# Performance work log

Hardware: AMD Instinct MI355X
Metric: run time of the kernel (lower is better)

## Reference

```python
"""Hybrid streaming encoder trunk: one inference step, DEPTH=2 layers of parallel head groups.

Each layer: x <- x + W_out( concat[ A(h) * silu(gA), B(h) * silu(gB), C(h) * silu(gC) ] ),
where h = RMSNorm(x) and a single combined input projection W_in produces every
branch input (q/k/v/gates) as a partition of its output columns:
  A: chunk-band attention (own chunk + 8 previous chunks of CHUNK=64 frames) with a learned
     per-head bias indexed by clipped relative distance (no rotary; A has its own scheme)
  B: short gated conv  B * conv_w3( C * h_in ), depthwise width-3 causal convolution
  C: differential attention  (softmax(Q1K1) - lambda softmax(Q2K2)) V, per-head RMSNorm,
     scaled by (1 - lambda_init), partial rotary (theta 500000) on the first quarter of each
     q/k map's dims, block-causal chunk mask over the whole past
A final RMSNorm follows the last layer.

Inputs:
  x_prompt   (BATCH, SEQ, D_MODEL)         first frames of new streams, positions 0..SEQ-1
  x_sample   (DEC_BATCH, DEC_SEQ, D_MODEL) next frames of running streams, positions PAST_LEN..
  cache_a_k, cache_a_v (DEPTH, DEC_BATCH, A_WIN, A_HEADS, HEAD_DIM), A_WIN = min(8*CHUNK, PAST_LEN)
  state_conv (DEPTH, DEC_BATCH, CONV_WIDTH-1, B_WIDTH)   last conv input rows (C*h_in)
  cache_c_k  (DEPTH, DEC_BATCH, PAST_LEN, C_HEADS, 2, C_QK_DIM)   rotated keys of both maps
  cache_c_v  (DEPTH, DEC_BATCH, PAST_LEN, C_HEADS, C_V_DIM)
  weights: norm_g (DEPTH, D_MODEL), w_in (DEPTH, D_MODEL, D_IN_PROJ), w_out (DEPTH, D_MIX, D_MODEL),
    rel_bias (DEPTH, A_HEADS, 2*REL_CLIP+1), conv_w (DEPTH, CONV_WIDTH, B_WIDTH),
    lam_q1/lam_k1/lam_q2/lam_k2 (DEPTH, C_QK_DIM), subln_g (DEPTH, C_V_DIM), final_g (D_MODEL,)

Returns the tuple:
  y_prompt (BATCH, SEQ, D_MODEL), y_sample (DEC_BATCH, DEC_SEQ, D_MODEL),
  new_a_k_prompt, new_a_v_prompt (DEPTH, BATCH, min(8*CHUNK, SEQ), A_HEADS, HEAD_DIM),
  new_conv_prompt (DEPTH, BATCH, CONV_WIDTH-1, B_WIDTH),
  new_c_k_prompt (DEPTH, BATCH, SEQ, C_HEADS, 2, C_QK_DIM),
  new_c_v_prompt (DEPTH, BATCH, SEQ, C_HEADS, C_V_DIM),
  new_a_k_sample, new_a_v_sample (DEPTH, DEC_BATCH, DEC_SEQ, A_HEADS, HEAD_DIM),
  new_conv_sample (DEPTH, DEC_BATCH, CONV_WIDTH-1, B_WIDTH),
  new_c_k_sample (DEPTH, DEC_BATCH, DEC_SEQ, C_HEADS, 2, C_QK_DIM),
  new_c_v_sample (DEPTH, DEC_BATCH, DEC_SEQ, C_HEADS, C_V_DIM)
"""
import math
import jax
import jax.numpy as jnp
from jax import lax
import numpy as np

D_MODEL = 1024
BATCH = 1
SEQ = 16384
DEPTH = 2
DEC_BATCH = 16
DEC_SEQ = 16
PAST_LEN = 4096

CHUNK = 64
D_MIX = 1024
HEAD_DIM = 64
A_HEADS = 8
A_PREV_CHUNKS = 8
REL_CLIP = 128
B_WIDTH = 256
CONV_WIDTH = 3
C_HEADS = 4
C_QK_DIM = 32
C_V_DIM = 64
C_WIDTH = 256
ROPE_DIMS = 8
ROPE_THETA = 500000.0
Q_BLOCK = 128
NORM_EPS = 1e-6
SUBLN_EPS = 1e-5
SPLITS = (512, 512, 512, 512, 256, 256, 256, 256, 256, 256, 256, 256)
D_IN_PROJ = 4096


def rmsnorm(x, g, eps=NORM_EPS):
    xf = x.astype(jnp.float32)
    y = xf * lax.rsqrt(jnp.mean(xf * xf, axis=-1, keepdims=True) + eps)
    return (y * g.astype(jnp.float32)).astype(x.dtype)


def split_projection(h, w_in):
    z = jnp.einsum('bsd,de->bse', h, w_in)
    bounds = np.cumsum(np.array(SPLITS))[:-1].tolist()
    return jnp.split(z, bounds, axis=-1)


def partial_rope(x, pos):
    half = ROPE_DIMS // 2
    inv_freq = ROPE_THETA ** (-jnp.arange(half, dtype=jnp.float32) * (2.0 / ROPE_DIMS))
    ang = pos.astype(jnp.float32)[:, None] * inv_freq[None, :]
    cos = jnp.cos(ang)[:, None, None, :]
    sin = jnp.sin(ang)[:, None, None, :]
    xr = x[..., :ROPE_DIMS].astype(jnp.float32)
    x1, x2 = xr[..., :half], xr[..., half:]
    rot = jnp.concatenate([x1 * cos - x2 * sin, x2 * cos + x1 * sin], axis=-1).astype(x.dtype)
    return jnp.concatenate([rot, x[..., ROPE_DIMS:]], axis=-1)


def rel_bias_lookup(table, dist):
    idx = jnp.clip(dist, -REL_CLIP, REL_CLIP) + REL_CLIP
    return table.astype(jnp.float32)[:, idx]


def band_attention_prompt(q, k, v, rel_bias):
    B, S, H, Dh = q.shape
    nc = S // CHUNK
    band = (A_PREV_CHUNKS + 1) * CHUNK
    pad = ((0, 0), (A_PREV_CHUNKS * CHUNK, 0), (0, 0), (0, 0))
    kp = jnp.pad(k, pad).reshape(B, nc + A_PREV_CHUNKS, CHUNK, H, Dh)
    vp = jnp.pad(v, pad).reshape(B, nc + A_PREV_CHUNKS, CHUNK, H, Dh)
    kb = jnp.concatenate([kp[:, j:j + nc] for j in range(A_PREV_CHUNKS + 1)], axis=2)
    vb = jnp.concatenate([vp[:, j:j + nc] for j in range(A_PREV_CHUNKS + 1)], axis=2)
    qc = q.reshape(B, nc, CHUNK, H, Dh)
    s = jnp.einsum('bcqhd,bckhd->bchqk', qc, kb).astype(jnp.float32) * (Dh ** -0.5)
    r = jnp.arange(band)
    dist = jnp.arange(CHUNK)[:, None] + A_PREV_CHUNKS * CHUNK - r[None, :]
    s = s + rel_bias_lookup(rel_bias, dist)[None, None]
    key_pos = jnp.arange(nc)[:, None] * CHUNK - A_PREV_CHUNKS * CHUNK + r[None, :]
    s = jnp.where((key_pos >= 0)[None, :, None, None, :], s, -jnp.inf)
    p = jax.nn.softmax(s, axis=-1).astype(v.dtype)
    o = jnp.einsum('bchqk,bckhd->bcqhd', p, vb)
    return o.reshape(B, S, H * Dh)


def band_attention_sample(q, k, v, cache_k, cache_v, rel_bias):
    B, T, H, Dh = q.shape
    W = cache_k.shape[1]
    kk = jnp.concatenate([cache_k, k], axis=1)
    vv = jnp.concatenate([cache_v, v], axis=1)
    s = jnp.einsum('bqhd,bkhd->bhqk', q, kk).astype(jnp.float32) * (Dh ** -0.5)
    dist = jnp.arange(T)[:, None] + W - jnp.arange(W + T)[None, :]
    s = s + rel_bias_lookup(rel_bias, dist)[None]
    p = jax.nn.softmax(s, axis=-1).astype(v.dtype)
    o = jnp.einsum('bhqk,bkhd->bqhd', p, vv)
    return o.reshape(B, T, H * Dh)


def causal_conv(up, w, T):
    out = up[:, 0:T] * w[0]
    for j in range(1, CONV_WIDTH):
        out = out + up[:, j:j + T] * w[j]
    return out


def diff_lambda(lq1, lk1, lq2, lk2, lam_init):
    f = lambda a: a.astype(jnp.float32)
    return jnp.exp(jnp.sum(f(lq1) * f(lk1))) - jnp.exp(jnp.sum(f(lq2) * f(lk2))) + lam_init


def diff_combine(s, lam, v):
    p = jax.nn.softmax(s, axis=-1)
    a = p[:, :, 0] - lam * p[:, :, 1]
    return jnp.einsum('bhqk,bkhe->bqhe', a.astype(v.dtype), v)


def diff_attention_prompt(q, k, v, lam):
    B, S, H, _, d = q.shape
    nb = S // Q_BLOCK
    q_blocks = jnp.moveaxis(q.reshape(B, nb, Q_BLOCK, H, 2, d), 1, 0)
    key_chunk = jnp.arange(S) // CHUNK

    def one_block(args):
        qb, bi = args
        q_chunk = (bi * Q_BLOCK + jnp.arange(Q_BLOCK)) // CHUNK
        s = jnp.einsum('bqhmd,bkhmd->bhmqk', qb, k).astype(jnp.float32) * (d ** -0.5)
        s = jnp.where((key_chunk[None, :] <= q_chunk[:, None])[None, None, None], s, -jnp.inf)
        return diff_combine(s, lam, v)

    o = lax.map(one_block, (q_blocks, jnp.arange(nb)))
    return jnp.moveaxis(o, 0, 1).reshape(B, S, H, -1)


def diff_attention_sample(q, k, v, cache_k, cache_v, lam):
    d = q.shape[-1]
    kk = jnp.concatenate([cache_k, k], axis=1)
    vv = jnp.concatenate([cache_v, v], axis=1)
    s = jnp.einsum('bqhmd,bkhmd->bhmqk', q, kk).astype(jnp.float32) * (d ** -0.5)
    return diff_combine(s, lam, vv)


def merge_branches(o_a, a_g, o_b, b_g, o_c, c_g, w_out):
    y = jnp.concatenate([o_a * jax.nn.silu(a_g), o_b * jax.nn.silu(b_g), o_c * jax.nn.silu(c_g)], axis=-1)
    return jnp.einsum('bse,ed->bsd', y, w_out)


def prompt_layer(x, g, w_in, w_out, rel_bias, conv_w, subln_g, lam, lam_init):
    B, S, _ = x.shape
    h = rmsnorm(x, g)
    a_q, a_k, a_v, a_g, b_b, b_c, b_h, b_g, c_q, c_k, c_v, c_g = split_projection(h, w_in)
    k = a_k.reshape(B, S, A_HEADS, HEAD_DIM)
    v = a_v.reshape(B, S, A_HEADS, HEAD_DIM)
    o_a = band_attention_prompt(a_q.reshape(B, S, A_HEADS, HEAD_DIM), k, v, rel_bias)
    keep = min(A_PREV_CHUNKS * CHUNK, S)
    up = jnp.pad(b_c * b_h, ((0, 0), (CONV_WIDTH - 1, 0), (0, 0)))
    o_b = b_b * causal_conv(up, conv_w, S)
    pos = jnp.arange(S)
    cq = partial_rope(c_q.reshape(B, S, C_HEADS, 2, C_QK_DIM), pos)
    ck = partial_rope(c_k.reshape(B, S, C_HEADS, 2, C_QK_DIM), pos)
    cv = c_v.reshape(B, S, C_HEADS, C_V_DIM)
    o = diff_attention_prompt(cq, ck, cv, lam)
    o_c = (rmsnorm(o, subln_g, SUBLN_EPS) * (1.0 - lam_init)).reshape(B, S, C_WIDTH)
    y = x + merge_branches(o_a, a_g, o_b, b_g, o_c, c_g, w_out)
    return y, (k[:, S - keep:], v[:, S - keep:], up[:, -(CONV_WIDTH - 1):], ck, cv)


def sample_layer(x, ca_k, ca_v, c_conv, cc_k, cc_v, g, w_in, w_out, rel_bias, conv_w, subln_g, lam, lam_init):
    B, T, _ = x.shape
    past = cc_k.shape[1]
    h = rmsnorm(x, g)
    a_q, a_k, a_v, a_g, b_b, b_c, b_h, b_g, c_q, c_k, c_v, c_g = split_projection(h, w_in)
    k = a_k.reshape(B, T, A_HEADS, HEAD_DIM)
    v = a_v.reshape(B, T, A_HEADS, HEAD_DIM)
    o_a = band_attention_sample(a_q.reshape(B, T, A_HEADS, HEAD_DIM), k, v, ca_k, ca_v, rel_bias)
    up = jnp.concatenate([c_conv, b_c * b_h], axis=1)
    o_b = b_b * causal_conv(up, conv_w, T)
    pos = past + jnp.arange(T)
    cq = partial_rope(c_q.reshape(B, T, C_HEADS, 2, C_QK_DIM), pos)
    ck = partial_rope(c_k.reshape(B, T, C_HEADS, 2, C_QK_DIM), pos)
    cv = c_v.reshape(B, T, C_HEADS, C_V_DIM)
    o = diff_attention_sample(cq, ck, cv, cc_k, cc_v, lam)
    o_c = (rmsnorm(o, subln_g, SUBLN_EPS) * (1.0 - lam_init)).reshape(B, T, C_WIDTH)
    y = x + merge_branches(o_a, a_g, o_b, b_g, o_c, c_g, w_out)
    return y, (k, v, up[:, -(CONV_WIDTH - 1):], ck, cv)


def setup_inputs(seed: int = 0) -> dict:
    key = jax.random.key(seed)
    ks = jax.random.split(key, 20)
    a_win = min(A_PREV_CHUNKS * CHUNK, PAST_LEN)

    def nrm(k, shape, scale=1.0):
        return scale * jax.random.normal(k, shape, dtype=jnp.float32)

    return {
        'x_prompt': nrm(ks[0], (BATCH, SEQ, D_MODEL)),
        'x_sample': nrm(ks[1], (DEC_BATCH, DEC_SEQ, D_MODEL)),
        'cache_a_k': nrm(ks[2], (DEPTH, DEC_BATCH, a_win, A_HEADS, HEAD_DIM)),
        'cache_a_v': nrm(ks[3], (DEPTH, DEC_BATCH, a_win, A_HEADS, HEAD_DIM)),
        'state_conv': nrm(ks[4], (DEPTH, DEC_BATCH, CONV_WIDTH - 1, B_WIDTH)),
        'cache_c_k': nrm(ks[5], (DEPTH, DEC_BATCH, PAST_LEN, C_HEADS, 2, C_QK_DIM)),
        'cache_c_v': nrm(ks[6], (DEPTH, DEC_BATCH, PAST_LEN, C_HEADS, C_V_DIM)),
        'norm_g': 1.0 + nrm(ks[7], (DEPTH, D_MODEL), 0.05),
        'w_in': nrm(ks[8], (DEPTH, D_MODEL, D_IN_PROJ), D_MODEL ** -0.5),
        'w_out': nrm(ks[9], (DEPTH, D_MIX, D_MODEL), D_MIX ** -0.5),
        'rel_bias': nrm(ks[10], (DEPTH, A_HEADS, 2 * REL_CLIP + 1), 0.2),
        'conv_w': nrm(ks[11], (DEPTH, CONV_WIDTH, B_WIDTH), CONV_WIDTH ** -0.5),
        'lam_q1': nrm(ks[12], (DEPTH, C_QK_DIM), 0.1),
        'lam_k1': nrm(ks[13], (DEPTH, C_QK_DIM), 0.1),
        'lam_q2': nrm(ks[14], (DEPTH, C_QK_DIM), 0.1),
        'lam_k2': nrm(ks[15], (DEPTH, C_QK_DIM), 0.1),
        'subln_g': 1.0 + nrm(ks[16], (DEPTH, C_V_DIM), 0.05),
        'final_g': 1.0 + nrm(ks[17], (D_MODEL,), 0.05),
    }


def reference(x_prompt, x_sample, cache_a_k, cache_a_v, state_conv, cache_c_k, cache_c_v,
              norm_g, w_in, w_out, rel_bias, conv_w, lam_q1, lam_k1, lam_q2, lam_k2, subln_g, final_g):
    xp, xs = x_prompt, x_sample
    p_ak, p_av, p_conv, p_ck, p_cv = [], [], [], [], []
    s_ak, s_av, s_conv, s_ck, s_cv = [], [], [], [], []
    for l in range(DEPTH):
        lam_init = 0.8 - 0.6 * math.exp(-0.3 * l)
        lam = diff_lambda(lam_q1[l], lam_k1[l], lam_q2[l], lam_k2[l], lam_init)
        xp, (ak, av, cs, ck, cv) = prompt_layer(xp, norm_g[l], w_in[l], w_out[l], rel_bias[l],
                                                conv_w[l], subln_g[l], lam, lam_init)
        p_ak.append(ak); p_av.append(av); p_conv.append(cs); p_ck.append(ck); p_cv.append(cv)
        xs, (ak, av, cs, ck, cv) = sample_layer(xs, cache_a_k[l], cache_a_v[l], state_conv[l],
                                                cache_c_k[l], cache_c_v[l], norm_g[l], w_in[l], w_out[l],
                                                rel_bias[l], conv_w[l], subln_g[l], lam, lam_init)
        s_ak.append(ak); s_av.append(av); s_conv.append(cs); s_ck.append(ck); s_cv.append(cv)
    y_prompt = rmsnorm(xp, final_g)
    y_sample = rmsnorm(xs, final_g)
    return (y_prompt, y_sample,
            jnp.stack(p_ak), jnp.stack(p_av), jnp.stack(p_conv), jnp.stack(p_ck), jnp.stack(p_cv),
            jnp.stack(s_ak), jnp.stack(s_av), jnp.stack(s_conv), jnp.stack(s_ck), jnp.stack(s_cv))
```

## Files before the change

### kernel.hip

```cpp
#include <hip/hip_runtime.h>
#include <hip/hip_cooperative_groups.h>
#include <cstdio>
#include <cstdint>
namespace cg = cooperative_groups;
namespace pg8 {
#define PG8_LAS __attribute__((address_space(3)))
typedef unsigned short bf16_t;
typedef short bf16x8 __attribute__((ext_vector_type(8)));
typedef float f32x4 __attribute__((ext_vector_type(4)));
typedef unsigned u32x4 __attribute__((ext_vector_type(4)));
constexpr int BM = 256, BK = 64, HALF = 128, HTB = HALF * BK * 2  , STAGE_BYTES = 8 * HTB, NXCD = 8, WGM = 8;

__host__ __device__ __forceinline__ int lds_byte(int r, int c) { const int st = (r >> 4) * 2 + (c >> 5), rr = r & 15, cc = c & 31, ob = rr * 64 + cc * 2; return st * 1024 + (ob ^ (((ob >> 9) & 1) << 5)); }
__host__ __device__ __forceinline__ void stage_rc(int b, int& R, int& C) { const int st = b / 1024, sb = b % 1024, swz = sb ^ (((sb >> 9) & 1) << 5); R = (st >> 1) * 16 + swz / 64; C = (st & 1) * 32 + (swz % 64) / 2; }
__host__ __device__ __forceinline__ int perm32(int rho) { const int n = rho >> 4, i = rho & 15; return 8 * (i >> 2) + 4 * n + (i & 3); }

struct Unit { int pm, pn; };
struct Gemm { const bf16_t* A; const bf16_t* Bt; int M, N, K; };

struct StaticOrder {
    int nM, nN, nwg, G, c;
    __host__ __device__ void init(int M, int N, int G_, int c_) { nM = M / BM; nN = N / BM; nwg = nM * nN; G = G_; c = c_; }
    __host__ __device__ bool next(int i, Unit& u) const {
        const long L = (long)i * G + c; if (L >= nwg) return false;
        int wgid = (int)L; { const int q = nwg / NXCD, r = nwg % NXCD, xcd = wgid % NXCD, off = wgid / NXCD; wgid = (xcd < r ? xcd * (q + 1) : r * (q + 1) + (xcd - r) * q) + off; }
        const int nig = WGM * nN, gid = wgid / nig, fm = gid * WGM, gsz = (nM - fm) < WGM ? (nM - fm) : WGM;
        u.pm = fm + ((wgid % nig) % gsz); u.pn = (wgid % nig) / gsz; return true;
    }
    __device__ __forceinline__ void a_ready(const Unit&) const {}
    __device__ __forceinline__ void done(const Unit&) const {}
};
struct OneUnit {
    int pm, pn;
    __host__ __device__ bool next(int i, Unit& u) const { if (i) return false; u.pm = pm; u.pn = pn; return true; }
    __device__ __forceinline__ void a_ready(const Unit&) const {}
    __device__ __forceinline__ void done(const Unit&) const {}
};
__device__ __forceinline__ unsigned cvt_pk_bf16(float lo, float hi) { unsigned r; asm volatile("v_cvt_pk_bf16_f32 %0, %1, %2" : "=v"(r) : "v"(lo), "v"(hi)); return r; }
typedef float f32x2 __attribute__((ext_vector_type(2)));
constexpr float LOG2E = 1.4426950408889634f;
constexpr float SC_QA = 0.125f * LOG2E;
constexpr float SC_QC = 0.17677669529663687f * LOG2E;
constexpr int ZLD = 4096, MROWS = 16640, NPROMPT = 16384;
constexpr size_t WSO_MiB = 1u << 20;
constexpr size_t WSO_PANEL = 512 * 4  , WSO_CTL = 0, WSO_SSQ1 = 16384 * 4, WSO_SSQ2 = (16384 + 32768) * 4, WSO_SSQ0 = 1 * WSO_MiB, WSO_ROPE = 2 * WSO_MiB, WSO_WIN = 4 * WSO_MiB, WSO_WOUT = 20 * WSO_MiB, WSO_XB = 24 * WSO_MiB,
                 WSO_YMIX = 60 * WSO_MiB, WSO_X1 = 96 * WSO_MiB, WSO_Z = 164 * WSO_MiB, WSO_END = 296 * WSO_MiB;
constexpr size_t OO_Y = 0, OO_AKP = 17039360, OO_AVP = OO_AKP + 524288, OO_CONVP = OO_AVP + 524288, OO_CKP = OO_CONVP + 1024, OO_CVP = OO_CKP + 8388608,
                 OO_AKS = OO_CVP + 8388608, OO_AVS = OO_AKS + 262144, OO_CONVS = OO_AVS + 262144, OO_CKS = OO_CONVS + 16384, OO_CVS = OO_CKS + 131072, OO_END = OO_CVS + 131072;
__device__ __forceinline__ float silu_f(float x) { return x * __builtin_amdgcn_rcpf(1.0f + __builtin_amdgcn_exp2f(-x * LOG2E)); }
struct EpiIn {
    static constexpr bool PERM = true, AFTER_DRAIN = false;
    unsigned char* ws; float* out; int l;
    __device__ __forceinline__ void operator()(const f32x4 (&acc)[2][2][4][2], const Unit& u, int wr, int wc, int fr, int fq) const {
        const int pn = u.pn, pm = u.pm;
        bf16_t* Z = (bf16_t*)(ws + WSO_Z); const float* ssq = (const float*)(ws + (l == 0 ? WSO_SSQ0 : WSO_SSQ1)); const float* rope = (const float*)(ws + WSO_ROPE);
        float* o_ak_p = out + OO_AKP + (size_t)l * 262144; float* o_av_p = out + OO_AVP + (size_t)l * 262144; float* o_ak_s = out + OO_AKS + (size_t)l * 131072; float* o_av_s = out + OO_AVS + (size_t)l * 131072;
        float* o_ck_p = out + OO_CKP + (size_t)l * 4194304; float* o_cv_p = out + OO_CVP + (size_t)l * 4194304; float* o_ck_s = out + OO_CKS + (size_t)l * 65536; float* o_cv_s = out + OO_CVS + (size_t)l * 65536;
        const int rowl = wr * 64 + fr;
        const int colb = pn * BM + wc * 32 + 8 * fq;
        const bool rope_tile = (pn == 12 || pn == 13);
        const bool do_rope = rope_tile && fq == 0;
        const float sc = (pn < 2) ? SC_QA : (pn == 12 ? SC_QC : 1.f);
        const bool do_silu = (pn == 6 || pn == 7 || pn == 11 || pn == 15);
        float* ob = nullptr; int old = 0, ocol0 = 0;
        if (pn >= 2 && pn <= 5) { old = 512; ocol0 = (pn >= 4) ? 1024 : 512;
            if (pm == 64) ob = (pn >= 4) ? o_av_s : o_ak_s; else if (pm >= 62) ob = ((pn >= 4) ? o_av_p : o_ak_p) + (size_t)(pm - 62) * 256 * 512; }
        else if (pn == 13 || pn == 14) { old = 256; ocol0 = (pn == 13) ? 3328 : 3584;
            if (pm == 64) ob = (pn == 13) ? o_ck_s : o_cv_s; else ob = ((pn == 13) ? o_ck_p : o_cv_p) + (size_t)pm * 256 * 256; }
#pragma unroll
        for (int ai = 0; ai < 2; ++ai)
#pragma unroll
            for (int m = 0; m < 4; ++m) {
                const int rl = rowl + ai * HALF + m * 16, row = pm * BM + rl;
                const float rs = __builtin_amdgcn_rsqf(ssq[row] * (1.0f / 1024.0f) + 1e-6f);
                f32x4 rc = {1.f, 1.f, 1.f, 1.f}, rsn = {0.f, 0.f, 0.f, 0.f};
                if (do_rope) { rc = *(const f32x4*)(rope + (size_t)row * 8); rsn = *(const f32x4*)(rope + (size_t)row * 8 + 4); }
#pragma unroll
                for (int bj = 0; bj < 2; ++bj) {
                    f32x4 v0 = acc[ai][bj][m][0] * rs, v1 = acc[ai][bj][m][1] * rs;
                    const int col = colb + bj * HALF;
                    if (rope_tile) { const f32x4 a = v0 * rc - v1 * rsn, b = v1 * rc + v0 * rsn; v0 = a; v1 = b; }
                    if (ob) { float* op = ob + (size_t)rl * old + (col - ocol0); *(f32x4*)op = v0; *(f32x4*)(op + 4) = v1; }
                    if (do_silu) { v0 = (f32x4){silu_f(v0[0]), silu_f(v0[1]), silu_f(v0[2]), silu_f(v0[3])}; v1 = (f32x4){silu_f(v1[0]), silu_f(v1[1]), silu_f(v1[2]), silu_f(v1[3])}; }
                    v0 = v0 * sc; v1 = v1 * sc;
                    u32x4 w; w.x = cvt_pk_bf16(v0[0], v0[1]); w.y = cvt_pk_bf16(v0[2], v0[3]); w.z = cvt_pk_bf16(v1[0], v1[1]); w.w = cvt_pk_bf16(v1[2], v1[3]);
                    *(u32x4*)(Z + (size_t)row * ZLD + col) = w;
                }
                asm volatile("" ::: "memory");
            }
    }
};
struct EpiOut {
    static constexpr bool PERM = true, AFTER_DRAIN = false;
    unsigned char* ws; const float* x_p; const float* x_s; int l; const float* fg; float* yout;
    __device__ __forceinline__ void operator()(f32x4 (&acc)[2][2][4][2], const Unit& u, int wr, int wc, int fr, int fq) const {
        const int pm = u.pm; const int colb = u.pn * BM + wc * 32 + 8 * fq;
        float* X1 = (float*)(ws + WSO_X1) + (size_t)pm * BM * 1024; bf16_t* XB = (bf16_t*)(ws + WSO_XB) + (size_t)pm * BM * 1024; float* ssq = (float*)(ws + (l == 0 ? WSO_SSQ1 : WSO_SSQ2)) + pm * BM;
        const float* res = (l == 0) ? ((pm == 64) ? x_s : x_p + (size_t)pm * BM * 1024) : X1;
        const unsigned off0 = (unsigned)(wr * 64 + fr) * 1024u + (unsigned)colb;
        const bool fuse = (l == 1 && pm < 64);
#pragma unroll
        for (int ai = 0; ai < 2; ++ai)
#pragma unroll
            for (int m = 0; m < 4; ++m) {
                const unsigned offr = off0 + (unsigned)(ai * HALF + m * 16) * 1024u; float q = 0.f;
#pragma unroll
                for (int bj = 0; bj < 2; ++bj) { const unsigned off = offr + bj * HALF;
                    const f32x4 v0 = acc[ai][bj][m][0] + *(const f32x4*)(res + off), v1 = acc[ai][bj][m][1] + *(const f32x4*)(res + off + 4);
                    if (fuse) { acc[ai][bj][m][0] = v0; acc[ai][bj][m][1] = v1; }
                    else {
                        *(f32x4*)(X1 + off) = v0; *(f32x4*)(X1 + off + 4) = v1;
                        u32x4 w; w.x = cvt_pk_bf16(v0[0], v0[1]); w.y = cvt_pk_bf16(v0[2], v0[3]); w.z = cvt_pk_bf16(v1[0], v1[1]); w.w = cvt_pk_bf16(v1[2], v1[3]);
                        *(u32x4*)(XB + off) = w; }
                    q += (v0[0] * v0[0] + v0[1] * v0[1]) + (v0[2] * v0[2] + v0[3] * v0[3]) + (v1[0] * v1[0] + v1[1] * v1[1]) + (v1[2] * v1[2] + v1[3] * v1[3]);
                    asm volatile("" ::: "memory"); }
                q += __shfl_xor(q, 16); q += __shfl_xor(q, 32);
                if (fq == 0) atomicAdd(ssq + (wr * 64 + fr + ai * HALF + m * 16), q);
                asm volatile("" ::: "memory");
            }
        if (fuse) {
            unsigned* cnt = (unsigned*)(ws + WSO_PANEL) + 64 * pm;
            asm volatile("s_waitcnt vmcnt(0)" ::: "memory");
            if (__builtin_amdgcn_readfirstlane(fr + 16 * fq) == (fr + 16 * fq)) __hip_atomic_fetch_add(cnt, 1u, __ATOMIC_RELAXED, __HIP_MEMORY_SCOPE_AGENT);
            unsigned spins = 0;
            while (__hip_atomic_load(cnt, __ATOMIC_RELAXED, __HIP_MEMORY_SCOPE_AGENT) < 32u) { __builtin_amdgcn_s_sleep(2); if (++spins > (1u << 22)) break; }
            float* yo = yout + (size_t)pm * BM * 1024;
#pragma unroll
            for (int ai = 0; ai < 2; ++ai)
#pragma unroll
                for (int m = 0; m < 4; ++m) {
                    const int rl = wr * 64 + fr + ai * HALF + m * 16;
                    const float sq = __hip_atomic_load(ssq + rl, __ATOMIC_RELAXED, __HIP_MEMORY_SCOPE_AGENT);
                    const float rs = __builtin_amdgcn_rsqf(sq * (1.0f / 1024.0f) + 1e-6f);
                    const unsigned offr = off0 + (unsigned)(ai * HALF + m * 16) * 1024u;
#pragma unroll
                    for (int bj = 0; bj < 2; ++bj) {
                        const f32x4 g0 = *(const f32x4*)(fg + colb + bj * HALF), g1 = *(const f32x4*)(fg + colb + bj * HALF + 4);
                        *(f32x4*)(yo + offr + bj * HALF) = acc[ai][bj][m][0] * rs * g0; *(f32x4*)(yo + offr + bj * HALF + 4) = acc[ai][bj][m][1] * rs * g1;
                        asm volatile("" ::: "memory"); }
                }
        }
    }
};
template <class Epi, class Sched, bool ALIGN_EPI = false, bool SP2 = false>
__device__ __forceinline__ void gemm_phase(PG8_LAS unsigned char* lds, const Gemm g, const Sched& S, const Epi& E) {
    int tid_ = threadIdx.x; asm volatile("" : "+v"(tid_));
    const int tid = tid_, wid = __builtin_amdgcn_readfirstlane(tid >> 6), lane = tid & 63, wr = wid >> 2, wc = wid & 3, fr = lane & 15, fq = lane >> 4;
    const int K = g.K, nt = K / BK;
    unsigned voffA[2], voffB[2];
#pragma unroll
    for (int i = 0; i < 2; ++i) { int R, C; stage_rc(tid * 16 + i * 8192, R, C); const int Rb = Epi::PERM ? ((R & ~31) + perm32(R & 31)) : R;
        voffA[i] = (unsigned)(R * K + C) * 2u; voffB[i] = (unsigned)(Rb * K + C) * 2u; }
    const size_t kstep = (size_t)(BK * 2);
    const size_t hstep = (size_t)HALF * K * 2;
    const size_t tstep = 2 * hstep;
    const unsigned ldsw = (unsigned)wid * 1024u;
    const int aoff = lds_byte(wr * 64 + fr, fq * 8), boff = lds_byte(wc * 32 + fr, fq * 8);
#define PG8_SA(b, h) (((b) * 2 + (h)) * HTB)
#define PG8_SB(b, h) ((4 + (b) * 2 + (h)) * HTB)
#define PG8_STAGE(bufoff, gbase, voff) do { _Pragma("unroll") for (int _i = 0; _i < 2; ++_i) \
        __builtin_amdgcn_global_load_lds((const unsigned*)((const char*)(gbase) + (voff)[_i]), (PG8_LAS unsigned*)(lds + (bufoff) + ldsw + _i * 8192), 16, 0, 0); } while (0)
#define PG8_LDA(dst, b, h) do { _Pragma("unroll") for (int m = 0; m < 4; ++m) _Pragma("unroll") for (int k = 0; k < 2; ++k) dst[m][k] = *(const PG8_LAS bf16x8*)(lds + PG8_SA(b, h) + aoff + m * 2048 + k * 1024); } while (0)
#define PG8_LDB(dst, b, h) do { _Pragma("unroll") for (int n = 0; n < 2; ++n) _Pragma("unroll") for (int k = 0; k < 2; ++k) dst[n][k] = *(const PG8_LAS bf16x8*)(lds + PG8_SB(b, h) + boff + n * 2048 + k * 1024); } while (0)
#define PG8_MMA(ai, bj, At, Bt) do { __builtin_amdgcn_s_setprio(1); _Pragma("unroll") for (int m = 0; m < 4; ++m) _Pragma("unroll") for (int n = 0; n < 2; ++n) _Pragma("unroll") for (int k = 0; k < 2; ++k) \
        acc[ai][bj][m][n] = __builtin_amdgcn_mfma_f32_16x16x32_bf16(Bt[n][k], At[m][k], acc[ai][bj][m][n], 0, 0, 0); __builtin_amdgcn_s_setprio(0); } while (0)
#define PG8_WAIT_V(n) asm volatile("s_waitcnt vmcnt(" #n ")" ::: "memory")
#define PG8_WAIT_L(n) asm volatile("s_waitcnt lgkmcnt(" #n ")" ::: "memory")
#define PG8_BAR __builtin_amdgcn_s_barrier()
#define PG8_SCHED __builtin_amdgcn_sched_barrier(0)
    Unit cur, nxt; int ui = 0;
    if (!S.next(0, cur)) return;
    f32x4 acc[2][2][4][2];
#pragma unroll
    for (int a = 0; a < 2; ++a)
#pragma unroll
        for (int b = 0; b < 2; ++b)
#pragma unroll
            for (int m = 0; m < 4; ++m)
#pragma unroll
                for (int n = 0; n < 2; ++n) acc[a][b][m][n] = (f32x4){0.f, 0.f, 0.f, 0.f};
    bf16x8 At[4][2], B0[2][2], B1[2][2];
    const char* cA = (const char*)g.A + (size_t)cur.pm * tstep; const char* cB = (const char*)g.Bt + (size_t)cur.pn * tstep;
    S.a_ready(cur);
    if constexpr (SP2) {
        PG8_STAGE(PG8_SB(0, 0), cB, voffB); PG8_STAGE(PG8_SB(0, 1), cB + hstep, voffB); PG8_STAGE(PG8_SA(0, 0), cA, voffA); PG8_STAGE(PG8_SA(0, 1), cA + hstep, voffA);
        if (wr == 1) PG8_BAR;
        PG8_WAIT_V(2); PG8_BAR;
        PG8_STAGE(PG8_SB(1, 0), cB + kstep, voffB); PG8_STAGE(PG8_SA(1, 0), cA + kstep, voffA); PG8_STAGE(PG8_SB(1, 1), cB + hstep + kstep, voffB);
        PG8_WAIT_V(6); PG8_BAR;
    } else {
        PG8_STAGE(PG8_SB(0, 0), cB, voffB); PG8_STAGE(PG8_SA(0, 0), cA, voffA); PG8_STAGE(PG8_SB(0, 1), cB + hstep, voffB); PG8_STAGE(PG8_SA(0, 1), cA + hstep, voffA);
        if (wr == 1) PG8_BAR;
        PG8_WAIT_V(4); PG8_BAR;
        PG8_STAGE(PG8_SB(1, 0), cB + kstep, voffB); PG8_STAGE(PG8_SA(1, 0), cA + kstep, voffA); PG8_STAGE(PG8_SB(1, 1), cB + hstep + kstep, voffB);
        PG8_WAIT_V(6); PG8_BAR;
    }
    for (;;) {
        const bool has_next = S.next(ui + 1, nxt);
        const char* nA = has_next ? (const char*)g.A + (size_t)nxt.pm * tstep : cA; const char* nB = has_next ? (const char*)g.Bt + (size_t)nxt.pn * tstep : cB;
        for (int t = 0; t < nt; t += 2) {
            const bool last = (t == nt - 2);
            const char* a1 = cA + (size_t)(t + 1) * kstep;
            const char* a2 = last ? nA : cA + (size_t)(t + 2) * kstep; const char* b2 = last ? nB : cB + (size_t)(t + 2) * kstep;
            const char* a3 = a2 + kstep; const char* b3 = b2 + kstep;
            if (last && has_next) S.a_ready(nxt);
            if constexpr (SP2) {
            PG8_LDB(B0, 0, 0); PG8_LDB(B1, 0, 1); PG8_SCHED; PG8_LDA(At, 0, 0); PG8_STAGE(PG8_SA(1, 1), a1 + hstep, voffA);
            PG8_WAIT_V(8); PG8_WAIT_L(0); PG8_BAR; PG8_MMA(0, 0, At, B0); PG8_MMA(0, 1, At, B1); PG8_BAR; PG8_SCHED;
            PG8_LDA(At, 0, 1); PG8_STAGE(PG8_SB(0, 0), b2, voffB); PG8_STAGE(PG8_SB(0, 1), b2 + hstep, voffB); PG8_STAGE(PG8_SA(0, 0), a2, voffA);
            PG8_WAIT_V(8); PG8_WAIT_L(0); PG8_BAR; PG8_MMA(1, 0, At, B0); PG8_MMA(1, 1, At, B1); PG8_BAR; PG8_SCHED;
            PG8_LDB(B0, 1, 0); PG8_LDB(B1, 1, 1); PG8_SCHED; PG8_LDA(At, 1, 0); PG8_STAGE(PG8_SA(0, 1), a2 + hstep, voffA);
            PG8_WAIT_V(8); PG8_WAIT_L(0); PG8_BAR; PG8_MMA(0, 0, At, B0); PG8_MMA(0, 1, At, B1); PG8_BAR; PG8_SCHED;
            PG8_LDA(At, 1, 1); PG8_STAGE(PG8_SB(1, 0), b3, voffB); PG8_STAGE(PG8_SB(1, 1), b3 + hstep, voffB); PG8_STAGE(PG8_SA(1, 0), a3, voffA);
            PG8_WAIT_V(8); PG8_WAIT_L(0); PG8_BAR; PG8_MMA(1, 0, At, B0); PG8_MMA(1, 1, At, B1); PG8_BAR; PG8_SCHED;
            } else {
            PG8_LDB(B0, 0, 0); PG8_SCHED; PG8_LDA(At, 0, 0); PG8_STAGE(PG8_SA(1, 1), a1 + hstep, voffA);
            PG8_WAIT_L(8); PG8_BAR; PG8_WAIT_L(0); PG8_MMA(0, 0, At, B0); PG8_BAR; PG8_SCHED;
            PG8_LDB(B1, 0, 1); PG8_STAGE(PG8_SB(0, 0), b2, voffB);
            PG8_BAR; PG8_WAIT_L(0); PG8_MMA(0, 1, At, B1); PG8_BAR;
            PG8_LDA(At, 0, 1); PG8_STAGE(PG8_SA(0, 0), a2, voffA);
            PG8_BAR; PG8_WAIT_L(0); PG8_MMA(1, 0, At, B0); PG8_BAR; PG8_SCHED;
            PG8_STAGE(PG8_SB(0, 1), b2 + hstep, voffB);
            PG8_WAIT_V(6); PG8_BAR; PG8_MMA(1, 1, At, B1); PG8_BAR;
            PG8_LDB(B0, 1, 0); PG8_SCHED; PG8_LDA(At, 1, 0); PG8_STAGE(PG8_SA(0, 1), a2 + hstep, voffA);
            PG8_WAIT_L(8); PG8_BAR; PG8_WAIT_L(0); PG8_MMA(0, 0, At, B0); PG8_BAR; PG8_SCHED;
            PG8_LDB(B1, 1, 1); PG8_STAGE(PG8_SB(1, 0), b3, voffB);
            PG8_BAR; PG8_WAIT_L(0); PG8_MMA(0, 1, At, B1); PG8_BAR;
            PG8_LDA(At, 1, 1); PG8_STAGE(PG8_SA(1, 0), a3, voffA);
            PG8_BAR; PG8_WAIT_L(0); PG8_MMA(1, 0, At, B0); PG8_BAR; PG8_SCHED;
            PG8_STAGE(PG8_SB(1, 1), b3 + hstep, voffB);
            PG8_WAIT_V(6); PG8_BAR; PG8_MMA(1, 1, At, B1); PG8_BAR;
            }
        }
        if constexpr (ALIGN_EPI) { if (wr == 0) PG8_BAR; }
        if constexpr (!Epi::AFTER_DRAIN) { E(acc, cur, wr, wc, fr, fq); S.done(cur); }
        if (!has_next) break;
#pragma unroll
        for (int a = 0; a < 2; ++a)
#pragma unroll
            for (int b = 0; b < 2; ++b)
#pragma unroll
                for (int m = 0; m < 4; ++m)
#pragma unroll
                    for (int n = 0; n < 2; ++n) acc[a][b][m][n] = (f32x4){0.f, 0.f, 0.f, 0.f};
        cur = nxt; cA = nA; cB = nB; ++ui;
        if constexpr (ALIGN_EPI) { if (wr == 1) PG8_BAR; }
    }
    PG8_WAIT_V(0);
    if constexpr (!ALIGN_EPI) { if (wr == 0) PG8_BAR; }
    PG8_BAR;
    if constexpr (Epi::AFTER_DRAIN) { E.fused(acc, cur, wr, wc, fr, fq, lds, wid, lane); S.done(cur); }
#undef PG8_SA
#undef PG8_SB
#undef PG8_STAGE
#undef PG8_LDA
#undef PG8_LDB
#undef PG8_MMA
#undef PG8_WAIT_V
#undef PG8_WAIT_L
#undef PG8_BAR
#undef PG8_SCHED
}
}
#define LAS __attribute__((address_space(3)))
typedef unsigned short bf16_t;
typedef LAS unsigned char* ldsp;
typedef short bf16x8 __attribute__((ext_vector_type(8)));
typedef short s16x4 __attribute__((ext_vector_type(4)));
typedef float f32x16 __attribute__((ext_vector_type(16)));
typedef float f32x4 __attribute__((ext_vector_type(4)));
typedef float f32x2 __attribute__((ext_vector_type(2)));
typedef unsigned u32x4 __attribute__((ext_vector_type(4)));
typedef unsigned u32x2 __attribute__((ext_vector_type(2)));
typedef __bf16 bf16x2_t __attribute__((ext_vector_type(2)));
using pg8::ZLD; using pg8::MROWS; using pg8::NPROMPT; using pg8::LOG2E;
__device__ __forceinline__ int crow(int r, int hi) { return (r & 3) + 8 * (r >> 2) + 4 * hi; }
__device__ __forceinline__ unsigned cvtpk(float lo, float hi) { f32x2 v = {lo, hi}; bf16x2_t b = __builtin_convertvector(v, bf16x2_t); return __builtin_bit_cast(unsigned, b); }
__device__ __forceinline__ float bf_lo(unsigned w) { return __uint_as_float(w << 16); }
__device__ __forceinline__ float bf_hi(unsigned w) { return __uint_as_float(w & 0xffff0000u); }
__device__ __forceinline__ float xhalf_max(float m) { auto rr = __builtin_amdgcn_permlane32_swap(__float_as_uint(m), __float_as_uint(m), false, false); return fmaxf(__uint_as_float(rr[0]), __uint_as_float(rr[1])); }
__device__ __forceinline__ float xhalf_sum(float m) { auto rr = __builtin_amdgcn_permlane32_swap(__float_as_uint(m), __float_as_uint(m), false, false); return __uint_as_float(rr[0]) + __uint_as_float(rr[1]); }
__device__ __forceinline__ s16x4 vtr(ldsp p) { typedef short v4i16_t __attribute__((ext_vector_type(4))); return __builtin_bit_cast(s16x4, __builtin_amdgcn_ds_read_tr16_b64_v4i16((LAS v4i16_t*)p)); }
__device__ __forceinline__ float max3f(float a, float b, float c) { float r; asm("v_max3_f32 %0, %1, %2, %3" : "=v"(r) : "v"(a), "v"(b), "v"(c)); return r; }
__device__ __forceinline__ float max2f(float a, float b) { float r; asm("v_max_f32_e32 %0, %1, %2" : "=v"(r) : "v"(a), "v"(b)); return r; }
__device__ __forceinline__ float sum8_s(float acc, float a, float b, float c, float d, float e, float f, float g, float h) {
    asm("s_nop 0\n\tv_add_f32_e32 %0, %0, %1\n\tv_add_f32_e32 %0, %0, %2\n\tv_add_f32_e32 %0, %0, %3\n\tv_add_f32_e32 %0, %0, %4\n\tv_add_f32_e32 %0, %0, %5\n\tv_add_f32_e32 %0, %0, %6\n\tv_add_f32_e32 %0, %0, %7\n\tv_add_f32_e32 %0, %0, %8"
        : "+v"(acc) : "v"(a), "v"(b), "v"(c), "v"(d), "v"(e), "v"(f), "v"(g), "v"(h));
    return acc; }
__device__ __forceinline__ float sum4_s(float acc, float a, float b, float c, float d) {
    asm("s_nop 0\n\tv_add_f32_e32 %0, %0, %1\n\tv_add_f32_e32 %0, %0, %2\n\tv_add_f32_e32 %0, %0, %3\n\tv_add_f32_e32 %0, %0, %4" : "+v"(acc) : "v"(a), "v"(b), "v"(c), "v"(d));
    return acc; }
__device__ __forceinline__ float fadd_s(float a, float b) { float r; asm("v_add_f32_e32 %0, %1, %2" : "=v"(r) : "v"(a), "v"(b)); return r; }
#define MFMA32(a, b, c) __builtin_amdgcn_mfma_f32_32x32x16_bf16((a), (b), (c), 0, 0, 0)

constexpr int KPITCH = 144, KT_BYTES = 64 * KPITCH, VT_BYTES = 8192, TILE_BYTES = KT_BYTES + VT_BYTES, BUF_BYTES = 2 * TILE_BYTES;
constexpr int COMB_OFF = 2 * BUF_BYTES, COMB_WAVE = 17408, TAB_OFF = COMB_OFF + 4 * COMB_WAVE, MISC_OFF = TAB_OFF + 1040, LDS_BYTES = 147456;
static_assert(MISC_OFF + 64 <= LDS_BYTES, "LDS map");
constexpr float NEG_BIG = -1.0e30f, THR = 8.0f;
struct AU {
    const bf16_t* q; int nq; int nt, ntc; const float* kc; const float* vc; int cp; const bf16_t* kz; const bf16_t* vz; int lastv; int nqg;
    int tlo0, thi0, tlo1, thi1; int qpos0, kpos0; const bf16_t* gate; bf16_t* y;
};
#ifndef ATTN_INL
#define ATTN_INL __forceinline__
#endif
template <int MODE  >
__device__ ATTN_INL void attn_unit(const AU& d, ldsp lds, float lam, float oml, const float* subg) {
    constexpr int NMAP = MODE == 0 ? 2 : 1, NSTEP = MODE == 0 ? 2 : 4;
    int tid_ = threadIdx.x; asm volatile("" : "+v"(tid_));
    const int tid = tid_, lane = tid & 63, wid = __builtin_amdgcn_readfirstlane(tid >> 6), qg = wid & 3, ks = wid >> 2, r32 = lane & 31, hi = lane >> 5;
    const int tlo = (qg >> 1) ? d.tlo1 : d.tlo0; int thi = (qg >> 1) ? d.thi1 : d.thi0; if (qg >= d.nqg) thi = -1;
    const LAS float* tab = (const LAS float*)(lds + TAB_OFF);
    bf16x8 qf[NMAP][NSTEP];
    { int qrow = 32 * qg + r32; if (qrow >= d.nq) qrow = d.nq - 1;
      const bf16_t* qp = d.q + (size_t)qrow * ZLD;
#pragma unroll
      for (int mp = 0; mp < NMAP; ++mp)
#pragma unroll
          for (int st = 0; st < NSTEP; ++st) qf[mp][st] = *(const bf16x8*)(qp + mp * 32 + st * 16 + hi * 8); }
    f32x16 O[NMAP][2]; float mref[NMAP], lsum[NMAP];
#pragma unroll
    for (int mp = 0; mp < NMAP; ++mp) { mref[mp] = 0.f; lsum[mp] = 0.f;
#pragma unroll
        for (int db = 0; db < 2; ++db)
#pragma unroll
            for (int i = 0; i < 16; ++i) O[mp][db][i] = 0.f; }
    const int lrow = tid >> 3, lch = tid & 7;
    const int kwoff = lrow * KPITCH + lch * 16, vwoff = (lch >> 2) * 4096 + lrow * 64 + (lch & 3) * 16;
    const int kroff = r32 * KPITCH + hi * 16;
    const int vroff = (4 * hi + ((lane & 15) >> 2)) * 64 + ((lane >> 4) & 1) * 32 + (lane & 3) * 8;
    u32x4 stK[2], stV[2];
    const int nit = (d.nt + 1) >> 1; bool started = false;
#define AT_ISSUE(IT) do { _Pragma("unroll") for (int i_ = 0; i_ < 2; ++i_) { const int t_ = 2 * (IT) + i_; if (t_ < d.nt && t_ >= d.ntc) { int r_ = lrow; if (t_ == d.nt - 1 && r_ >= d.lastv) r_ = d.lastv - 1; \
        const size_t off_ = ((size_t)(t_ - d.ntc) * 64 + r_) * ZLD + lch * 8; stK[i_] = *(const u32x4*)(d.kz + off_); stV[i_] = *(const u32x4*)(d.vz + off_); } } } while (0)
#define AT_WRITE(IT, BUF) do { _Pragma("unroll") for (int i_ = 0; i_ < 2; ++i_) { const int t_ = 2 * (IT) + i_; if (t_ < d.nt) { u32x4 kk_, vv_; if (t_ >= d.ntc) { kk_ = stK[i_]; vv_ = stV[i_]; } else { \
        const size_t off_ = ((size_t)t_ * 64 + lrow) * d.cp + lch * 8; const f32x4 a_ = *(const f32x4*)(d.kc + off_), b_ = *(const f32x4*)(d.kc + off_ + 4), c_ = *(const f32x4*)(d.vc + off_), e_ = *(const f32x4*)(d.vc + off_ + 4); \
        kk_ = (u32x4){cvtpk(a_[0], a_[1]), cvtpk(a_[2], a_[3]), cvtpk(b_[0], b_[1]), cvtpk(b_[2], b_[3])}; vv_ = (u32x4){cvtpk(c_[0], c_[1]), cvtpk(c_[2], c_[3]), cvtpk(e_[0], e_[1]), cvtpk(e_[2], e_[3])}; } \
        *(LAS u32x4*)((BUF) + i_ * TILE_BYTES + kwoff) = kk_; *(LAS u32x4*)((BUF) + i_ * TILE_BYTES + KT_BYTES + vwoff) = vv_; } } } while (0)
    AT_ISSUE(0);
    for (int it = 0; it < nit; ++it) {
        const ldsp buf = lds + (it & 1) * BUF_BYTES;
        AT_WRITE(it, buf);
        __builtin_amdgcn_s_waitcnt(0);
        __syncthreads();
        if (it + 1 < nit) AT_ISSUE(it + 1);
        const int t = 2 * it + ks;
        if (t >= tlo && t <= thi) {
            const ldsp Kt = buf + ks * TILE_BYTES, Vt = Kt + KT_BYTES;
            const int valid = (t == d.nt - 1) ? d.lastv : 64;
            f32x16 S0[NMAP], S1[NMAP];
#define AT_QK(MP) do { f32x16 negm_; _Pragma("unroll") for (int i = 0; i < 16; ++i) negm_[i] = -mref[MP]; \
                _Pragma("unroll") for (int st = 0; st < NSTEP; ++st) { \
                    const bf16x8 a0_ = *(const LAS bf16x8*)(Kt + kroff + ((MP) * 32 + st * 16) * 2); \
                    const bf16x8 a1_ = *(const LAS bf16x8*)(Kt + kroff + 32 * KPITCH + ((MP) * 32 + st * 16) * 2); \
                    if (st == 0) { S0[MP] = MFMA32(a0_, qf[MP][st], negm_); S1[MP] = MFMA32(a1_, qf[MP][st], negm_); } \
                    else { S0[MP] = MFMA32(a0_, qf[MP][st], S0[MP]); S1[MP] = MFMA32(a1_, qf[MP][st], S1[MP]); } } \
                if (MODE == 1) { const int qpos = d.qpos0 + 32 * qg + r32, kp0 = d.kpos0 + 64 * t; \
                    if (d.qpos0 + 32 * qg - (kp0 + 63) >= 128) { const float c = tab[256]; _Pragma("unroll") for (int i = 0; i < 16; ++i) { S0[MP][i] += c; S1[MP][i] += c; } } \
                    else { _Pragma("unroll") for (int i = 0; i < 16; ++i) { int dd = qpos - (kp0 + crow(i, hi)); int d0 = min(max(dd, -128), 128), d1 = min(max(dd - 32, -128), 128); S0[MP][i] += tab[d0 + 128]; S1[MP][i] += tab[d1 + 128]; } } } \
                if (valid < 64) { _Pragma("unroll") for (int i = 0; i < 16; ++i) { const int k = crow(i, hi); if (k >= valid) S0[MP][i] = NEG_BIG; if (k + 32 >= valid) S1[MP][i] = NEG_BIG; } } } while (0)
#define AT_SLOW(MP) do { asm volatile("s_nop 15\n\ts_nop 7" : "+v"(S0[MP]), "+v"(S1[MP])); \
                float ra_ = max3f(S0[MP][0], S0[MP][1], S1[MP][0]), rb_ = max3f(S0[MP][2], S0[MP][3], S1[MP][1]); ra_ = max3f(ra_, S1[MP][2], S1[MP][3]); \
                _Pragma("unroll") for (int i = 4; i < 16; i += 4) { ra_ = max3f(ra_, S0[MP][i], S0[MP][i + 1]); rb_ = max3f(rb_, S0[MP][i + 2], S0[MP][i + 3]); ra_ = max3f(ra_, S1[MP][i], S1[MP][i + 1]); rb_ = max3f(rb_, S1[MP][i + 2], S1[MP][i + 3]); } \
                const float rm_ = xhalf_max(max2f(ra_, rb_)); \
                const float dl_ = started ? fmaxf(rm_, 0.f) : rm_, al_ = started ? __builtin_amdgcn_exp2f(-dl_) : 1.f; \
                mref[MP] += dl_; lsum[MP] *= al_; \
                _Pragma("unroll") for (int i = 0; i < 16; ++i) { S0[MP][i] -= dl_; S1[MP][i] -= dl_; } \
                _Pragma("unroll") for (int db = 0; db < 2; ++db) _Pragma("unroll") for (int i = 0; i < 16; ++i) O[MP][db][i] *= al_; } while (0)
#define AT_EXPSUM(MP) do { sa = 0.f; sb = 0.f; \
                _Pragma("unroll") for (int i = 0; i < 16; ++i) { S0[MP][i] = __builtin_amdgcn_exp2f(S0[MP][i]); S1[MP][i] = __builtin_amdgcn_exp2f(S1[MP][i]); } \
                _Pragma("unroll") for (int i = 0; i < 16; i += 8) { sa = sum8_s(sa, S0[MP][i], S0[MP][i + 1], S0[MP][i + 2], S0[MP][i + 3], S0[MP][i + 4], S0[MP][i + 5], S0[MP][i + 6], S0[MP][i + 7]); \
                    sb = sum8_s(sb, S1[MP][i], S1[MP][i + 1], S1[MP][i + 2], S1[MP][i + 3], S1[MP][i + 4], S1[MP][i + 5], S1[MP][i + 6], S1[MP][i + 7]); } } while (0)
#define AT_CVT(MP) do { _Pragma("unroll") for (int s_ = 0; s_ < 2; ++s_) { \
                u32x4 w0_ = {cvtpk(S0[MP][8 * s_], S0[MP][8 * s_ + 1]), cvtpk(S0[MP][8 * s_ + 2], S0[MP][8 * s_ + 3]), cvtpk(S0[MP][8 * s_ + 4], S0[MP][8 * s_ + 5]), cvtpk(S0[MP][8 * s_ + 6], S0[MP][8 * s_ + 7])}; \
                u32x4 w1_ = {cvtpk(S1[MP][8 * s_], S1[MP][8 * s_ + 1]), cvtpk(S1[MP][8 * s_ + 2], S1[MP][8 * s_ + 3]), cvtpk(S1[MP][8 * s_ + 4], S1[MP][8 * s_ + 5]), cvtpk(S1[MP][8 * s_ + 6], S1[MP][8 * s_ + 7])}; \
                Pf[s_] = __builtin_bit_cast(bf16x8, w0_); Pf[2 + s_] = __builtin_bit_cast(bf16x8, w1_); } } while (0)
#define AT_VF(J) ({ const s16x4 lo_ = vfr[2 * (J)], hh_ = vfr[2 * (J) + 1]; (bf16x8){lo_[0], lo_[1], lo_[2], lo_[3], hh_[0], hh_[1], hh_[2], hh_[3]}; })
#define AT_VLOAD() do { _Pragma("unroll") for (int j_ = 0; j_ < 8; ++j_) { vfr[2 * j_] = vtr(Vt + vroff + (j_ & 1) * 4096 + (j_ >> 1) * 1024); vfr[2 * j_ + 1] = vtr(Vt + vroff + (j_ & 1) * 4096 + (j_ >> 1) * 1024 + 512); } } while (0)
#define SBAR() __builtin_amdgcn_sched_barrier(0)
            float sa, sb; bf16x8 Pf[4]; s16x4 vfr[16];
            AT_QK(0);
            if (!started) AT_SLOW(0);
            if (NMAP == 2) {
                constexpr int M1 = NMAP - 1;
                bf16x8 kf1[4]; f32x16 negm1;
#pragma unroll
                for (int st = 0; st < 2; ++st) { kf1[2 * st] = *(const LAS bf16x8*)(Kt + kroff + (32 + st * 16) * 2); kf1[2 * st + 1] = *(const LAS bf16x8*)(Kt + kroff + 32 * KPITCH + (32 + st * 16) * 2); }
#pragma unroll
                for (int i = 0; i < 16; ++i) negm1[i] = -mref[M1];
                sa = 0.f; sb = 0.f;
                SBAR();
#pragma unroll
                for (int g = 0; g < 4; ++g) {
                    if (g == 0) S0[M1] = MFMA32(kf1[0], qf[M1][0], negm1); else if (g == 1) S1[M1] = MFMA32(kf1[1], qf[M1][0], negm1);
                    else if (g == 2) S0[M1] = MFMA32(kf1[2], qf[M1][1], S0[M1]); else S1[M1] = MFMA32(kf1[3], qf[M1][1], S1[M1]);
                    SBAR();
#pragma unroll
                    for (int i = 4 * g; i < 4 * g + 4; ++i) { S0[0][i] = __builtin_amdgcn_exp2f(S0[0][i]); S1[0][i] = __builtin_amdgcn_exp2f(S1[0][i]); }
                    if (g & 1) sb = sum8_s(sb, S0[0][4 * g], S0[0][4 * g + 1], S0[0][4 * g + 2], S0[0][4 * g + 3], S1[0][4 * g], S1[0][4 * g + 1], S1[0][4 * g + 2], S1[0][4 * g + 3]);
                    else sa = sum8_s(sa, S0[0][4 * g], S0[0][4 * g + 1], S0[0][4 * g + 2], S0[0][4 * g + 3], S1[0][4 * g], S1[0][4 * g + 1], S1[0][4 * g + 2], S1[0][4 * g + 3]);
                    SBAR();
                }
                if (valid < 64) {
#pragma unroll
                    for (int i = 0; i < 16; ++i) { const int k = crow(i, hi); if (k >= valid) S0[M1][i] = NEG_BIG; if (k + 32 >= valid) S1[M1][i] = NEG_BIG; } }
            } else AT_EXPSUM(0);
            if (started && __any(!(sa + sb <= 256.0f))) { AT_QK(0); AT_SLOW(0); AT_EXPSUM(0); }
            lsum[0] += sa + sb;
            AT_VLOAD();
            AT_CVT(0);
            if (NMAP == 2) {
                constexpr int M1 = NMAP - 1;
                if (!started) AT_SLOW(M1);
                sa = 0.f; sb = 0.f;
                SBAR();
#pragma unroll
                for (int j = 0; j < 8; ++j) {
                    O[0][j & 1] = MFMA32(AT_VF(j), Pf[j >> 1], O[0][j & 1]);
                    SBAR();
                    S0[M1][2 * j] = __builtin_amdgcn_exp2f(S0[M1][2 * j]); S0[M1][2 * j + 1] = __builtin_amdgcn_exp2f(S0[M1][2 * j + 1]);
                    S1[M1][2 * j] = __builtin_amdgcn_exp2f(S1[M1][2 * j]); S1[M1][2 * j + 1] = __builtin_amdgcn_exp2f(S1[M1][2 * j + 1]);
                    if (j & 1) sb = sum4_s(sb, S0[M1][2 * j], S0[M1][2 * j + 1], S1[M1][2 * j], S1[M1][2 * j + 1]); else sa = sum4_s(sa, S0[M1][2 * j], S0[M1][2 * j + 1], S1[M1][2 * j], S1[M1][2 * j + 1]);
                    SBAR();
                }
                if (started && __any(!(sa + sb <= 256.0f))) { AT_QK(M1); AT_SLOW(M1); AT_EXPSUM(M1); }
                lsum[M1] += sa + sb;
                AT_CVT(M1);
                SBAR();
#pragma unroll
                for (int j = 0; j < 8; ++j) O[M1][j & 1] = MFMA32(AT_VF(j), Pf[j >> 1], O[M1][j & 1]);
            } else {
#pragma unroll
                for (int j = 0; j < 8; ++j) O[0][j & 1] = MFMA32(AT_VF(j), Pf[j >> 1], O[0][j & 1]);
            }
#undef AT_SLOW
#undef AT_EXPSUM
#undef AT_CVT
#undef AT_VF
#undef AT_VLOAD
#undef SBAR
            started = true;
#undef AT_QK
        }
    }
#undef AT_ISSUE
#undef AT_WRITE
    __syncthreads();
    if (!started) {
#pragma unroll
        for (int mp = 0; mp < NMAP; ++mp) mref[mp] = NEG_BIG;
    }
    const ldsp cw = lds + COMB_OFF + qg * COMB_WAVE;
    if (ks == 1 && qg < d.nqg) {
#pragma unroll
        for (int mp = 0; mp < NMAP; ++mp) {
#pragma unroll
            for (int db = 0; db < 2; ++db)
#pragma unroll
                for (int i = 0; i < 16; ++i) *(LAS float*)(cw + ((mp * 2 + db) * 16 + i) * 256 + lane * 4) = O[mp][db][i];
            *(LAS float*)(cw + 16384 + (mp * 2) * 256 + lane * 4) = mref[mp]; *(LAS float*)(cw + 16384 + (mp * 2 + 1) * 256 + lane * 4) = lsum[mp];
        }
    }
    __syncthreads();
    if (ks == 0 && qg < d.nqg) {
        float linv[NMAP];
#pragma unroll
        for (int mp = 0; mp < NMAP; ++mp) {
            const float mb = *(const LAS float*)(cw + 16384 + (mp * 2) * 256 + lane * 4), lb = *(const LAS float*)(cw + 16384 + (mp * 2 + 1) * 256 + lane * 4);
            const float mt = fmaxf(mref[mp], mb), aa = __builtin_amdgcn_exp2f(mref[mp] - mt), ab = __builtin_amdgcn_exp2f(mb - mt);
            const float l = xhalf_sum(lsum[mp] * aa + lb * ab);
            linv[mp] = 1.0f / l;
#pragma unroll
            for (int db = 0; db < 2; ++db)
#pragma unroll
                for (int i = 0; i < 16; ++i) O[mp][db][i] = O[mp][db][i] * aa + *(const LAS float*)(cw + ((mp * 2 + db) * 16 + i) * 256 + lane * 4) * ab;
        }
        float fin = 1.f;
        if (MODE == 0) {
            const float i1 = linv[0], i2 = lam * linv[NMAP - 1]; float ss = 0.f;
#pragma unroll
            for (int db = 0; db < 2; ++db)
#pragma unroll
                for (int i = 0; i < 16; ++i) { const float o = O[0][db][i] * i1 - O[NMAP - 1][db][i] * i2; O[0][db][i] = o; ss += o * o; }
            ss = xhalf_sum(ss);
            fin = __builtin_amdgcn_rsqf(ss * (1.0f / 64.0f) + 1e-5f) * oml;
        } else fin = linv[0];
        const int row = 32 * qg + r32;
        if (row < d.nq) {
#pragma unroll
            for (int db = 0; db < 2; ++db)
#pragma unroll
                for (int g4 = 0; g4 < 4; ++g4) {
                    const int d0 = 32 * db + 8 * g4 + 4 * hi;
                    const u32x2 gw = *(const u32x2*)(d.gate + (size_t)row * ZLD + d0);
                    f32x4 sg = {1.f, 1.f, 1.f, 1.f}; if (MODE == 0) sg = *(const f32x4*)(subg + d0);
                    const float y0 = O[0][db][4 * g4] * fin * sg[0] * bf_lo(gw.x), y1 = O[0][db][4 * g4 + 1] * fin * sg[1] * bf_hi(gw.x);
                    const float y2 = O[0][db][4 * g4 + 2] * fin * sg[2] * bf_lo(gw.y), y3 = O[0][db][4 * g4 + 3] * fin * sg[3] * bf_hi(gw.y);
                    *(u32x2*)(d.y + (size_t)row * 1024 + d0) = (u32x2){cvtpk(y0, y1), cvtpk(y2, y3)};
                }
        }
    }
}
using namespace pg8;
constexpr size_t WS_CTL = WSO_CTL, CTL_BYTES = 1u << 20, WS_SSQ0 = WSO_SSQ0, WS_ROPE = WSO_ROPE, WS_WIN = WSO_WIN, WS_WOUT = WSO_WOUT, WS_XB = WSO_XB, WS_YMIX = WSO_YMIX, WS_X1 = WSO_X1, WS_Z = WSO_Z, WS_END = WSO_END;
static_assert((size_t)MROWS * 1024 * 2 <= 36u * (1u << 20) && (size_t)MROWS * 1024 * 4 <= 68u * (1u << 20) && (size_t)MROWS * 4096 * 2 <= 132u * (1u << 20), "ws map");
constexpr int CTL_Q0 = 0, CTL_SI = 64, CTL_SM = 128, CTL_SSQ1 = 16384, CTL_SSQ2 = 16384 + 32768;
static_assert((CTL_SSQ2 + MROWS) * 4 <= (int)CTL_BYTES, "ctl");
constexpr size_t O_Y = OO_Y, O_CONVP = OO_CONVP, O_CONVS = OO_CONVS, O_END = OO_END;
struct Args { const float* in[18]; float* out; unsigned char* ws; };

__device__ __forceinline__ float wave_sum(float v) {
#pragma unroll
    for (int o = 1; o < 64; o <<= 1) v += __shfl_xor(v, o);
    return v;
}
__device__ __forceinline__ unsigned f2bf(float f) { unsigned u = __builtin_bit_cast(unsigned, f); return (u + 0x7fffu + ((u >> 16) & 1u)) >> 16; }
__device__ __forceinline__ unsigned pk2(float lo, float hi) { return f2bf(lo) | (f2bf(hi) << 16); }
__device__ __forceinline__ void p0_transpose_item(const float* W, const float* g, int K, int N, bf16_t* WT, LAS float* scr, int item, int lane) {
    const int nblk = N / 32, kb = item / nblk, nb = item % nblk, k0 = 64 * kb, n0 = 32 * nb;
#pragma unroll 8
    for (int i = 0; i < 32; ++i) { const int kk = 2 * i + (lane >> 5); const float gs = g ? g[k0 + kk] : 1.f; scr[kk * 33 + (lane & 31)] = W[(size_t)(k0 + kk) * N + n0 + (lane & 31)] * gs; }
    asm volatile("s_waitcnt lgkmcnt(0)" ::: "memory");
    const int c = lane & 7;
#pragma unroll
    for (int j = 0; j < 4; ++j) { const int n = (lane >> 3) + 8 * j; const LAS float* s = scr + (8 * c) * 33 + n;
        u32x4 o; o.x = pk2(s[0 * 33], s[1 * 33]); o.y = pk2(s[2 * 33], s[3 * 33]); o.z = pk2(s[4 * 33], s[5 * 33]); o.w = pk2(s[6 * 33], s[7 * 33]);
        *(u32x4*)(WT + (size_t)(n0 + n) * K + k0 + 8 * c) = o; }
    asm volatile("s_waitcnt lgkmcnt(0)" ::: "memory");
}

__global__ void __launch_bounds__(512) fwd_megakernel(Args args) {
    extern __shared__ __attribute__((aligned(16))) unsigned char lds_raw[];
    cg::grid_group grid = cg::this_grid();
    const ldsp lds = (ldsp)lds_raw;
    const int tid = threadIdx.x, lane = tid & 63, wave = __builtin_amdgcn_readfirstlane(tid >> 6);
    const int G = gridDim.x, bx = blockIdx.x;
    unsigned char* ws = args.ws; float* out = args.out;
    unsigned* ctl = (unsigned*)(ws + WS_CTL);
    float* SSQ0 = (float*)(ws + WS_SSQ0); float* SSQ1 = (float*)ctl + CTL_SSQ1; float* SSQ2 = (float*)ctl + CTL_SSQ2;
    float* ROPE = (float*)(ws + WS_ROPE);
    bf16_t* WIN = (bf16_t*)(ws + WS_WIN); bf16_t* WOUT = (bf16_t*)(ws + WS_WOUT);
    bf16_t* XB = (bf16_t*)(ws + WS_XB); bf16_t* YMIX = (bf16_t*)(ws + WS_YMIX); float* X1 = (float*)(ws + WS_X1); bf16_t* Z = (bf16_t*)(ws + WS_Z);
    const float* x_p = args.in[0]; const float* x_s = args.in[1];

    {
        LAS float* scr = (LAS float*)(lds + wave * 16384);
        const int gw = bx * 8 + wave, NGW = G * 8;
        constexpr int I_IN = (1024 / 64) * (4096 / 32), I_OUT = (1024 / 64) * (1024 / 32), NITEMS = 2 * I_IN + 2 * I_OUT;
        for (int it = gw; it < NITEMS; it += NGW) {
            int r = it;
            if (r < 2 * I_IN) { const int l = r / I_IN; r -= l * I_IN; p0_transpose_item(args.in[8] + (size_t)l * 1024 * 4096, args.in[7] + l * 1024, 1024, 4096, WIN + (size_t)l * 4096 * 1024, scr, r, lane); }
            else { r -= 2 * I_IN; const int l = r / I_OUT; r -= l * I_OUT; p0_transpose_item(args.in[9] + (size_t)l * 1024 * 1024, nullptr, 1024, 1024, WOUT + (size_t)l * 1024 * 1024, scr, r, lane); }
        }
        for (int m = gw; m < MROWS; m += NGW) {
            const float* xr = (m < NPROMPT) ? x_p + (size_t)m * 1024 : x_s + (size_t)(m - NPROMPT) * 1024;
            f32x4 v[4]; float s = 0.f;
#pragma unroll
            for (int j = 0; j < 4; ++j) { v[j] = *((const f32x4*)xr + lane + 64 * j); s += (v[j][0] * v[j][0] + v[j][1] * v[j][1]) + (v[j][2] * v[j][2] + v[j][3] * v[j][3]); }
            s = wave_sum(s);
            if (lane == 0) SSQ0[m] = s;
#pragma unroll
            for (int j = 0; j < 4; ++j) *((u32x2*)(XB + (size_t)m * 1024) + lane + 64 * j) = (u32x2){cvtpk(v[j][0], v[j][1]), cvtpk(v[j][2], v[j][3])};
        }
        for (int e = bx * 512 + tid; e < MROWS * 4; e += G * 512) {
            const int row = e >> 2, i = e & 3; const int pos = (row < NPROMPT) ? row : 4096 + ((row - NPROMPT) & 15);
            const float invf = (i == 0) ? 1.0f : (i == 1 ? 0.037606030930863934f : (i == 2 ? 0.0014142135623730950f : 5.318295896944988e-05f));
            const float ang = (float)pos * invf;
            const double rev = (double)ang * 0.15915494309189535; const float fr = (float)(rev - __builtin_rint(rev));
            ROPE[(size_t)row * 8 + i] = __builtin_amdgcn_cosf(fr); ROPE[(size_t)row * 8 + 4 + i] = __builtin_amdgcn_sinf(fr);
        }
    }
    grid.sync();

    for (int l = 0; l < 2; ++l) {
        {
            pg8::Gemm g{XB, WIN + (size_t)l * 4096 * 1024, NPROMPT, 4096, 1024}; pg8::StaticOrder S; S.init(NPROMPT, 4096, G, bx);
            pg8::EpiIn E{ws, out, l};

#ifndef NO_GEMM1
            pg8::gemm_phase<pg8::EpiIn, pg8::StaticOrder, true, true>(lds, g, S, E);
#ifdef PROBE_P1X
            if (l == 0) { grid.sync(); pg8::gemm_phase<pg8::EpiIn, pg8::StaticOrder, true, true>(lds, g, S, E); }
#endif
#endif

        }
        grid.sync();
        {
            const float lam_init = (l == 0) ? 0.2f : 0.35550906759096927f;
            float d1 = 0.f, d2 = 0.f;
            for (int i = 0; i < 32; ++i) { d1 += args.in[12][l * 32 + i] * args.in[13][l * 32 + i]; d2 += args.in[14][l * 32 + i] * args.in[15][l * 32 + i]; }
            const float lam = __expf(d1) - __expf(d2) + lam_init, oml = 1.0f - lam_init;
            const float* subg = args.in[16] + l * 64;
            volatile LAS int* misc = (volatile LAS int*)(lds + MISC_OFF);
            constexpr int N_SI = 16, N_PC = 512, N_SC = 64, N_PA = 1024, N_SA = 128, N_CV = 130, N_SO = 4, N_TOT = N_SI + N_PC + N_SC + N_PA + N_SA + N_CV + N_SO;
            constexpr unsigned N_SMIX = N_SC + N_SA + 2;
#ifndef PROBE_P2X
#define PROBE_P2X 1
#endif
            for (int rep = 0; rep < ((l == 0) ? PROBE_P2X : 1); ++rep) {
            if (rep > 0) grid.sync();
            for (;;) {
                __syncthreads();
                if (tid == 0) misc[0] = (int)atomicAdd(ctl + CTL_Q0 + l + 2 * rep, 1u);
                __syncthreads();
                int ui = misc[0]; ui = __builtin_amdgcn_readfirstlane(ui);
                if (ui >= N_TOT) break;
                AU d; d.kc = nullptr; d.vc = nullptr; d.cp = 0; d.ntc = 0; d.lastv = 64; d.nqg = 4; d.tlo1 = 0; d.thi1 = -1; d.qpos0 = 0; d.kpos0 = 0;
                int kind;
                int idx = ui;
                if (idx < 16) kind = 5; else if (idx < 256) { kind = 0; idx -= 16; } else if (idx < 320) { kind = 1; idx -= 256; } else if (idx < 448) { kind = 3; idx -= 320; } else if (idx < 450) { kind = 4; idx = 128 + (idx - 448); }
                else if (idx < 454) { kind = 6; idx -= 450; } else if (idx < 726) { kind = 0; idx = 240 + (idx - 454); } else if (idx < 1750) { kind = 2; idx -= 726; } else { kind = 4; idx -= 1750; }
#ifdef PROBE_ONLY_KIND
                if (rep > 0 && kind != PROBE_ONLY_KIND) continue;
#endif
                if (rep > 0 && kind >= 5) continue;
                const bool smp_unit = (kind == 1 || kind == 3 || (kind == 4 && idx >= 128));
                if (smp_unit || kind == 6) {
                    if (tid == 0) {
                        unsigned* cnt = ctl + (kind == 6 ? CTL_SM : CTL_SI) + l; const unsigned want = (kind == 6) ? N_SMIX : (unsigned)N_SI;
                        while (__hip_atomic_load(cnt, __ATOMIC_RELAXED, __HIP_MEMORY_SCOPE_AGENT) < want) __builtin_amdgcn_s_sleep(8);
                        __builtin_amdgcn_fence(__ATOMIC_ACQUIRE, "agent");
                        asm volatile("s_waitcnt vmcnt(0)" ::: "memory");
                    }
                    __syncthreads();
                }
                if (kind >= 5) {
                    if (kind == 5) { pg8::Gemm g{XB, WIN + (size_t)l * 4096 * 1024, MROWS, 4096, 1024}; pg8::OneUnit S{64, idx}; pg8::EpiIn E{ws, out, l};
                        pg8::gemm_phase<pg8::EpiIn, pg8::OneUnit, false, true>(lds, g, S, E); }
                    else { pg8::Gemm g{YMIX, WOUT + (size_t)l * 1024 * 1024, MROWS, 1024, 1024}; pg8::OneUnit S{64, idx}; pg8::EpiOut E{ws, x_p, x_s, l, args.in[17], out};
                        pg8::gemm_phase<pg8::EpiOut, pg8::OneUnit, false, true>(lds, g, S, E); }
                }
                else if (kind == 0) {
                    const int u = 127 - (idx >> 2), h = idx & 3; const size_t r0 = (size_t)128 * u;
                    d.q = Z + r0 * ZLD + 3072 + 64 * h; d.nq = 128; d.nt = 2 * u + 2; d.kz = Z + 3328 + 64 * h; d.vz = Z + 3584 + 64 * h;
                    d.tlo0 = 0; d.thi0 = d.nt - 2; d.tlo1 = 0; d.thi1 = d.nt - 1; d.gate = Z + r0 * ZLD + 3840 + 64 * h; d.y = YMIX + r0 * 1024 + 768 + 64 * h;

#ifndef NO_ATTN0
                    attn_unit<0>(d, lds, lam, oml, subg);
#endif

                } else if (kind == 1) {
                    const int b = idx >> 2, h = idx & 3; const size_t r0 = (size_t)NPROMPT + 16 * b;
                    d.q = Z + r0 * ZLD + 3072 + 64 * h; d.nq = 16; d.nt = 65; d.ntc = 64; d.cp = 256;
                    d.kc = args.in[5] + ((size_t)(l * 16 + b) * 4096) * 256 + 64 * h; d.vc = args.in[6] + ((size_t)(l * 16 + b) * 4096) * 256 + 64 * h;
                    d.kz = Z + r0 * ZLD + 3328 + 64 * h; d.vz = Z + r0 * ZLD + 3584 + 64 * h; d.lastv = 16; d.nqg = 1; d.tlo0 = 0; d.thi0 = 64;
                    d.gate = Z + r0 * ZLD + 3840 + 64 * h; d.y = YMIX + r0 * 1024 + 768 + 64 * h;

#ifndef NO_ATTN0
                    attn_unit<0>(d, lds, lam, oml, subg);
#endif

                } else if (kind == 2 || kind == 3) {
                    int h;
                    if (kind == 2) {
                        h = idx & 7; const int cp = idx >> 3, c0 = max(0, 2 * cp - 8); const size_t r0 = (size_t)128 * cp;
                        d.q = Z + r0 * ZLD + 64 * h; d.nq = 128; d.nt = 2 * cp + 2 - c0; d.kz = Z + (size_t)64 * c0 * ZLD + 512 + 64 * h; d.vz = Z + (size_t)64 * c0 * ZLD + 1024 + 64 * h;
                        d.tlo0 = 0; d.thi0 = 2 * cp - c0; d.tlo1 = max(0, 2 * cp + 1 - 8) - c0; d.thi1 = 2 * cp + 1 - c0; d.qpos0 = 128 * cp; d.kpos0 = 64 * c0;
                        d.gate = Z + r0 * ZLD + 1536 + 64 * h; d.y = YMIX + r0 * 1024 + 64 * h;
                    } else {
                        h = idx & 7; const int b = idx >> 3; const size_t r0 = (size_t)NPROMPT + 16 * b;
                        d.q = Z + r0 * ZLD + 64 * h; d.nq = 16; d.nt = 9; d.ntc = 8; d.cp = 512;
                        d.kc = args.in[2] + ((size_t)(l * 16 + b) * 512) * 512 + 64 * h; d.vc = args.in[3] + ((size_t)(l * 16 + b) * 512) * 512 + 64 * h;
                        d.kz = Z + r0 * ZLD + 512 + 64 * h; d.vz = Z + r0 * ZLD + 1024 + 64 * h; d.lastv = 16; d.nqg = 1; d.tlo0 = 0; d.thi0 = 8; d.qpos0 = 512; d.kpos0 = 0;
                        d.gate = Z + r0 * ZLD + 1536 + 64 * h; d.y = YMIX + r0 * 1024 + 64 * h;
                    }
                    if (tid < 257) ((LAS float*)(lds + TAB_OFF))[tid] = args.in[10][(size_t)(l * 8 + h) * 257 + tid] * LOG2E;

#ifndef NO_ATTN1
                    attn_unit<1>(d, lds, 0.f, 0.f, nullptr);
#endif

                } else {
                    int tq_ = threadIdx.x; asm volatile("" : "+v"(tq_));
                    const int c8 = (tq_ & 31) * 8, rr = tq_ >> 5;
                    const float* cw = args.in[11] + (size_t)l * 3 * 256 + c8;
                    float w0[8], w1[8], w2[8];
#pragma unroll
                    for (int j = 0; j < 8; ++j) { w0[j] = cw[j]; w1[j] = cw[256 + j]; w2[j] = cw[512 + j]; }
                    for (int g = 0; g < 8; ++g) {
                        const int row = 128 * idx + 16 * g + rr; const bool smp = row >= NPROMPT; const int t = smp ? ((row - NPROMPT) & 15) : row, b = (row - NPROMPT) >> 4;
                        const bf16_t* zr = Z + (size_t)row * ZLD;
                        float u0[8], u1[8], u2[8];
                        { const u32x4 c = *(const u32x4*)(zr + 2304 + c8), hh = *(const u32x4*)(zr + 2560 + c8);
#pragma unroll
                          for (int j = 0; j < 4; ++j) { u0[2 * j] = bf_lo(c[j]) * bf_lo(hh[j]); u0[2 * j + 1] = bf_hi(c[j]) * bf_hi(hh[j]); } }
                        if (t >= 1) { const u32x4 c = *(const u32x4*)(zr - ZLD + 2304 + c8), hh = *(const u32x4*)(zr - ZLD + 2560 + c8);
#pragma unroll
                          for (int j = 0; j < 4; ++j) { u1[2 * j] = bf_lo(c[j]) * bf_lo(hh[j]); u1[2 * j + 1] = bf_hi(c[j]) * bf_hi(hh[j]); } }
                        else if (smp) { const float* sp = args.in[4] + ((size_t)(l * 16 + b) * 2 + 1) * 256 + c8;
#pragma unroll
                          for (int j = 0; j < 8; ++j) u1[j] = sp[j]; }
                        else {
#pragma unroll
                          for (int j = 0; j < 8; ++j) u1[j] = 0.f; }
                        if (t >= 2) { const u32x4 c = *(const u32x4*)(zr - 2 * ZLD + 2304 + c8), hh = *(const u32x4*)(zr - 2 * ZLD + 2560 + c8);
#pragma unroll
                          for (int j = 0; j < 4; ++j) { u2[2 * j] = bf_lo(c[j]) * bf_lo(hh[j]); u2[2 * j + 1] = bf_hi(c[j]) * bf_hi(hh[j]); } }
                        else if (smp) { const float* sp = args.in[4] + ((size_t)(l * 16 + b) * 2 + t) * 256 + c8;
#pragma unroll
                          for (int j = 0; j < 8; ++j) u2[j] = sp[j]; }
                        else {
#pragma unroll
                          for (int j = 0; j < 8; ++j) u2[j] = 0.f; }
                        const u32x4 bb = *(const u32x4*)(zr + 2048 + c8), bg = *(const u32x4*)(zr + 2816 + c8);
                        float y[8];
#pragma unroll
                        for (int j = 0; j < 4; ++j) {
                            y[2 * j] = bf_lo(bb[j]) * (u2[2 * j] * w0[2 * j] + u1[2 * j] * w1[2 * j] + u0[2 * j] * w2[2 * j]) * bf_lo(bg[j]);
                            y[2 * j + 1] = bf_hi(bb[j]) * (u2[2 * j + 1] * w0[2 * j + 1] + u1[2 * j + 1] * w1[2 * j + 1] + u0[2 * j + 1] * w2[2 * j + 1]) * bf_hi(bg[j]); }
                        *(u32x4*)(YMIX + (size_t)row * 1024 + 512 + c8) = (u32x4){cvtpk(y[0], y[1]), cvtpk(y[2], y[3]), cvtpk(y[4], y[5]), cvtpk(y[6], y[7])};
                        float* so = nullptr;
                        if (!smp && row >= NPROMPT - 2) so = out + O_CONVP + (size_t)l * 512 + (size_t)(row - (NPROMPT - 2)) * 256 + c8;
                        if (smp && t >= 14) so = out + O_CONVS + (size_t)l * 8192 + (size_t)b * 512 + (size_t)(t - 14) * 256 + c8;
                        if (so) { *(f32x4*)so = (f32x4){u0[0], u0[1], u0[2], u0[3]}; *(f32x4*)(so + 4) = (f32x4){u0[4], u0[5], u0[6], u0[7]}; }
                    }
                }
                if (smp_unit || kind == 5) {
                    asm volatile("s_waitcnt vmcnt(0)" ::: "memory");
                    __syncthreads();
                    if (tid == 0) { __builtin_amdgcn_fence(__ATOMIC_RELEASE, "agent"); asm volatile("s_waitcnt vmcnt(0)" ::: "memory");
                        __hip_atomic_fetch_add(ctl + (kind == 5 ? CTL_SI : CTL_SM) + l, 1u, __ATOMIC_RELAXED, __HIP_MEMORY_SCOPE_AGENT); }
                }
            }
            }
        }
        grid.sync();
        {
            pg8::Gemm g{YMIX, WOUT + (size_t)l * 1024 * 1024, NPROMPT, 1024, 1024}; pg8::StaticOrder S; S.init(NPROMPT, 1024, G, bx);
            pg8::EpiOut E{ws, x_p, x_s, l, args.in[17], out};

#ifndef NO_GEMM2
            pg8::gemm_phase<pg8::EpiOut, pg8::StaticOrder, true, true>(lds, g, S, E);
#endif

            if (l == 1 && wave == 0 && bx < MROWS - NPROMPT) {
                int ln_ = threadIdx.x & 63; asm volatile("" : "+v"(ln_));
                const int lane = ln_;
                const int m = NPROMPT + bx; const float rs = __builtin_amdgcn_rsqf(SSQ2[m] * (1.0f / 1024.0f) + 1e-6f);
#pragma unroll
                for (int j = 0; j < 4; ++j) { const f32x4 v = *((const f32x4*)(X1 + (size_t)m * 1024) + lane + 64 * j); *((f32x4*)(out + O_Y + (size_t)m * 1024) + lane + 64 * j) = v * rs * *((const f32x4*)args.in[17] + lane + 64 * j); }
            }
        }
        if (l == 0) grid.sync();
    }
}

extern "C" void kernel_launch(void* const* d_in, const int* in_sizes, int n_in, void* d_out, int out_size, void* d_ws, size_t ws_size, hipStream_t stream) {
    static int grid_blocks = 0;
    if (!grid_blocks) {
        if (n_in != 18 || (size_t)out_size != O_END || ws_size < WS_END) { fprintf(stderr, "kernel_launch: unexpected shapes n_in %d out %d ws %zu\n", n_in, out_size, ws_size); grid_blocks = -1; return; }
        int dev = 0, cus = 0, per_cu = 0;
        hipGetDevice(&dev); hipDeviceGetAttribute(&cus, hipDeviceAttributeMultiprocessorCount, dev);
        hipFuncSetAttribute((const void*)fwd_megakernel, hipFuncAttributeMaxDynamicSharedMemorySize, LDS_BYTES);
        hipOccupancyMaxActiveBlocksPerMultiprocessor(&per_cu, (const void*)fwd_megakernel, 512, LDS_BYTES);
        if (per_cu < 1) { fprintf(stderr, "kernel_launch: occupancy query says %d blocks per CU\n", per_cu); per_cu = 1; }
        if (per_cu > 1) per_cu = 1;
        grid_blocks = cus * per_cu;
    }
    if (grid_blocks < 0) return;
    hipMemsetAsync((char*)d_ws + WS_CTL, 0, CTL_BYTES, stream);
    Args a{};
    for (int i = 0; i < 18; ++i) a.in[i] = (const float*)d_in[i];
    a.out = (float*)d_out; a.ws = (unsigned char*)d_ws;
    void* kargs[] = {&a};
    hipError_t e = hipLaunchCooperativeKernel((const void*)fwd_megakernel, dim3(grid_blocks), dim3(512), kargs, LDS_BYTES, stream);
    if (e != hipSuccess) fprintf(stderr, "cooperative launch failed: %s (grid %d)\n", hipGetErrorString(e), grid_blocks);
}
```

Measured before the change: 1.446 ms.

## Restructure attention unit with wide mode, precomputed bias table and K prefetch

Adds a WIDE attention mode in which each wave owns 64 query rows, stages Q in LDS and walks key tiles itself without a split-K combine. The relative-bias table is rebuilt as a pre-clipped, distance-indexed table, so the bias add becomes a plain indexed LDS read. The first K fragments are now loaded before the next-tile global issue, and the PV step interleaves conversion with the MFMAs. The lambda-init scaling becomes a per-layer constant selector. WIDE (MODE 2) is never instantiated here, so only the bias, prefetch and PV-interleave changes run by default; the unused path adds code-size and register-pressure risk.

```diff
diff --git a/kernel.hip b/kernel.hip
--- a/kernel.hip
+++ b/kernel.hip
@@ -294,30 +294,43 @@
 #define MFMA32(a, b, c) __builtin_amdgcn_mfma_f32_32x32x16_bf16((a), (b), (c), 0, 0, 0)
 
 constexpr int KPITCH = 144, KT_BYTES = 64 * KPITCH, VT_BYTES = 8192, TILE_BYTES = KT_BYTES + VT_BYTES, BUF_BYTES = 2 * TILE_BYTES;
-constexpr int COMB_OFF = 2 * BUF_BYTES, COMB_WAVE = 17408, TAB_OFF = COMB_OFF + 4 * COMB_WAVE, MISC_OFF = TAB_OFF + 1040, LDS_BYTES = 147456;
+constexpr int COMB_OFF = 2 * BUF_BYTES, COMB_WAVE = 17408, TAB_OFF = COMB_OFF + 4 * COMB_WAVE, TAB_N = 640, TAB_DDMAX = 576, MISC_OFF = TAB_OFF + TAB_N * 4 + 16, LDS_BYTES = 147456;
 static_assert(MISC_OFF + 64 <= LDS_BYTES, "LDS map");
 constexpr float NEG_BIG = -1.0e30f, THR = 8.0f;
 struct AU {
     const bf16_t* q; int nq; int nt, ntc; const float* kc; const float* vc; int cp; const bf16_t* kz; const bf16_t* vz; int lastv; int nqg;
-    int tlo0, thi0, tlo1, thi1; int qpos0, kpos0; const bf16_t* gate; bf16_t* y;
+    int tlo0, thi0, tlo1, thi1; int qpos0, kpos0; const bf16_t* gate; bf16_t* y; const float* tabsrc;
 };
 #ifndef ATTN_INL
 #define ATTN_INL __forceinline__
 #endif
 template <int MODE  >
-__device__ ATTN_INL void attn_unit(const AU& d, ldsp lds, float lam, float oml, const float* subg) {
-    constexpr int NMAP = MODE == 0 ? 2 : 1, NSTEP = MODE == 0 ? 2 : 4;
+__device__ ATTN_INL void attn_unit(const AU& d, ldsp lds, float lam, int lsel, const float* subg) {
+    constexpr bool WIDE = (MODE == 2), BIAS = (MODE != 0);
+    constexpr int NMAP = (MODE == 1) ? 1 : 2, NSTEP = (MODE == 0) ? 2 : 4, NSUB = WIDE ? 2 : 1;
+#define KC(MP) ((MODE == 0) ? (MP) * 32 : 0)
     int tid_ = threadIdx.x; asm volatile("" : "+v"(tid_));
-    const int tid = tid_, lane = tid & 63, wid = __builtin_amdgcn_readfirstlane(tid >> 6), qg = wid & 3, ks = wid >> 2, r32 = lane & 31, hi = lane >> 5;
-    const int tlo = (qg >> 1) ? d.tlo1 : d.tlo0; int thi = (qg >> 1) ? d.thi1 : d.thi0; if (qg >= d.nqg) thi = -1;
+    const int tid = tid_, lane = tid & 63, wid = __builtin_amdgcn_readfirstlane(tid >> 6), qg = WIDE ? wid : (wid & 3), ks = WIDE ? 0 : (wid >> 2), r32 = lane & 31, hi = lane >> 5;
+    int tlo = (qg >> 1) ? d.tlo1 : d.tlo0; int thi = (qg >> 1) ? d.thi1 : d.thi0; if (qg >= d.nqg) thi = -1;
+    if (WIDE) { thi = d.tlo0 + wid; tlo = max(thi - 8, 0); }
+    const int qoff0 = WIDE ? 64 * wid : 32 * qg;
     const LAS float* tab = (const LAS float*)(lds + TAB_OFF);
+    if (BIAS) { for (int j = tid; j < TAB_N; j += 512) ((LAS float*)(lds + TAB_OFF))[j] = d.tabsrc[min(max(TAB_DDMAX - j, -128), 128) + 128] * LOG2E; }
     bf16x8 qf[NMAP][NSTEP];
-    { int qrow = 32 * qg + r32; if (qrow >= d.nq) qrow = d.nq - 1;
+    const ldsp Qw = lds + COMB_OFF + wid * 8192;
+    if (WIDE) {
+        u32x4 qv_[8];
+#pragma unroll
+        for (int j = 0; j < 8; ++j) qv_[j] = *(const u32x4*)(d.q + (size_t)(qoff0 + lane) * ZLD + j * 8);
+#pragma unroll
+        for (int j = 0; j < 8; ++j) *(LAS u32x4*)(Qw + lane * 128 + ((j ^ (lane & 7)) * 16)) = qv_[j];
+    }
+#define QFRAG(MP, ST) (WIDE ? *(const LAS bf16x8*)(Qw + (32 * (MP) + r32) * 128 + ((((ST) * 2 + hi) ^ (r32 & 7)) * 16)) : qf[MP][ST])
+#pragma unroll
+    for (int mp = 0; mp < (WIDE ? 0 : NMAP); ++mp) { int qrow = qoff0 + r32; if (qrow >= d.nq) qrow = d.nq - 1;
       const bf16_t* qp = d.q + (size_t)qrow * ZLD;
 #pragma unroll
-      for (int mp = 0; mp < NMAP; ++mp)
-#pragma unroll
-          for (int st = 0; st < NSTEP; ++st) qf[mp][st] = *(const bf16x8*)(qp + mp * 32 + st * 16 + hi * 8); }
+      for (int st = 0; st < NSTEP; ++st) qf[mp][st] = *(const bf16x8*)(qp + KC(mp) + st * 16 + hi * 8); }
     f32x16 O[NMAP][2]; float mref[NMAP], lsum[NMAP];
 #pragma unroll
     for (int mp = 0; mp < NMAP; ++mp) { mref[mp] = 0.f; lsum[mp] = 0.f;
@@ -331,9 +344,9 @@
     const int vroff = (4 * hi + ((lane & 15) >> 2)) * 64 + ((lane >> 4) & 1) * 32 + (lane & 3) * 8;
     u32x4 stK[2], stV[2];
     const int nit = (d.nt + 1) >> 1; bool started = false;
-#define AT_ISSUE(IT) do { _Pragma("unroll") for (int i_ = 0; i_ < 2; ++i_) { const int t_ = 2 * (IT) + i_; if (t_ < d.nt && t_ >= d.ntc) { int r_ = lrow; if (t_ == d.nt - 1 && r_ >= d.lastv) r_ = d.lastv - 1; \
+#define AT_ISSUE(IT) do { if (!WIDE) _Pragma("unroll") for (int i_ = 0; i_ < 2; ++i_) { const int t_ = 2 * (IT) + i_; if (t_ < d.nt && t_ >= d.ntc) { int r_ = lrow; if (t_ == d.nt - 1 && r_ >= d.lastv) r_ = d.lastv - 1; \
         const size_t off_ = ((size_t)(t_ - d.ntc) * 64 + r_) * ZLD + lch * 8; stK[i_] = *(const u32x4*)(d.kz + off_); stV[i_] = *(const u32x4*)(d.vz + off_); } } } while (0)
-#define AT_WRITE(IT, BUF) do { _Pragma("unroll") for (int i_ = 0; i_ < 2; ++i_) { const int t_ = 2 * (IT) + i_; if (t_ < d.nt) { u32x4 kk_, vv_; if (t_ >= d.ntc) { kk_ = stK[i_]; vv_ = stV[i_]; } else { \
+#define AT_WRITE(IT, BUF) do { _Pragma("unroll") for (int i_ = 0; i_ < 2; ++i_) { const int t_ = 2 * (IT) + i_; if (t_ < d.nt) { u32x4 kk_, vv_; if (WIDE) { const size_t off_ = ((size_t)t_ * 64 + lrow) * ZLD + lch * 8; kk_ = *(const u32x4*)(d.kz + off_); vv_ = *(const u32x4*)(d.vz + off_); } else if (t_ >= d.ntc) { kk_ = stK[i_]; vv_ = stV[i_]; } else { \
         const size_t off_ = ((size_t)t_ * 64 + lrow) * d.cp + lch * 8; const f32x4 a_ = *(const f32x4*)(d.kc + off_), b_ = *(const f32x4*)(d.kc + off_ + 4), c_ = *(const f32x4*)(d.vc + off_), e_ = *(const f32x4*)(d.vc + off_ + 4); \
         kk_ = (u32x4){cvtpk(a_[0], a_[1]), cvtpk(a_[2], a_[3]), cvtpk(b_[0], b_[1]), cvtpk(b_[2], b_[3])}; vv_ = (u32x4){cvtpk(c_[0], c_[1]), cvtpk(c_[2], c_[3]), cvtpk(e_[0], e_[1]), cvtpk(e_[2], e_[3])}; } \
         *(LAS u32x4*)((BUF) + i_ * TILE_BYTES + kwoff) = kk_; *(LAS u32x4*)((BUF) + i_ * TILE_BYTES + KT_BYTES + vwoff) = vv_; } } } while (0)
@@ -343,19 +356,34 @@
         AT_WRITE(it, buf);
         __builtin_amdgcn_s_waitcnt(0);
         __syncthreads();
-        if (it + 1 < nit) AT_ISSUE(it + 1);
-        const int t = 2 * it + ks;
-        if (t >= tlo && t <= thi) {
-            const ldsp Kt = buf + ks * TILE_BYTES, Vt = Kt + KT_BYTES;
+#pragma nounroll
+        for (int sub = 0; sub < NSUB; ++sub) {
+        const int t = 2 * it + (WIDE ? sub : ks);
+        const bool vis = (t >= tlo && t <= thi);
+        const ldsp Kt = buf + (WIDE ? sub : ks) * TILE_BYTES, Vt = Kt + KT_BYTES;
+        bf16x8 kf0[2 * NSTEP];
+        if (vis) {
+#pragma unroll
+            for (int st = 0; st < (WIDE ? 2 : NSTEP); ++st) { kf0[2 * st] = *(const LAS bf16x8*)(Kt + kroff + (st * 16) * 2); kf0[2 * st + 1] = *(const LAS bf16x8*)(Kt + kroff + 32 * KPITCH + (st * 16) * 2); }
+        }
+        __builtin_amdgcn_sched_barrier(0);
+        if (sub == 0 && it + 1 < nit) AT_ISSUE(it + 1);
+        __builtin_amdgcn_sched_barrier(0);
+        if (vis) {
             const int valid = (t == d.nt - 1) ? d.lastv : 64;
             f32x16 S0[NMAP], S1[NMAP];
+#define AT_BIAS(MP) do { const int qb_ = d.qpos0 + qoff0 + (WIDE ? 32 * (MP) : 0), kp0_ = d.kpos0 + 64 * t; \
+                if (qb_ - (kp0_ + 63) >= 128) { const float c_ = tab[TAB_DDMAX - 128]; _Pragma("unroll") for (int i = 0; i < 16; ++i) { S0[MP][i] += c_; S1[MP][i] += c_; } } \
+                else { int j0_ = TAB_DDMAX - (qb_ + r32 - kp0_ - 4 * hi); asm volatile("" : "+v"(j0_)); const LAS float* tb_ = tab + j0_; \
+                    _Pragma("unroll") for (int i = 0; i < 16; ++i) { S0[MP][i] += tb_[(i & 3) + 8 * (i >> 2)]; S1[MP][i] += tb_[(i & 3) + 8 * (i >> 2) + 32]; } } } while (0)
 #define AT_QK(MP) do { f32x16 negm_; _Pragma("unroll") for (int i = 0; i < 16; ++i) negm_[i] = -mref[MP]; \
                 _Pragma("unroll") for (int st = 0; st < NSTEP; ++st) { \
-                    const bf16x8 a0_ = *(const LAS bf16x8*)(Kt + kroff + ((MP) * 32 + st * 16) * 2); \
-                    const bf16x8 a1_ = *(const LAS bf16x8*)(Kt + kroff + 32 * KPITCH + ((MP) * 32 + st * 16) * 2); \
-                    if (st == 0) { S0[MP] = MFMA32(a0_, qf[MP][st], negm_); S1[MP] = MFMA32(a1_, qf[MP][st], negm_); } \
-                    else { S0[MP] = MFMA32(a0_, qf[MP][st], S0[MP]); S1[MP] = MFMA32(a1_, qf[MP][st], S1[MP]); } } \
-                if (MODE == 1) { const int qpos = d.qpos0 + 32 * qg + r32, kp0 = d.kpos0 + 64 * t; \
+                    const bf16x8 a0_ = *(const LAS bf16x8*)(Kt + kroff + (KC(MP) + st * 16) * 2); \
+                    const bf16x8 a1_ = *(const LAS bf16x8*)(Kt + kroff + 32 * KPITCH + (KC(MP) + st * 16) * 2); \
+                    if (st == 0) { S0[MP] = MFMA32(a0_, QFRAG(MP, st), negm_); S1[MP] = MFMA32(a1_, QFRAG(MP, st), negm_); } \
+                    else { S0[MP] = MFMA32(a0_, QFRAG(MP, st), S0[MP]); S1[MP] = MFMA32(a1_, QFRAG(MP, st), S1[MP]); } } \
+                if (BIAS) AT_BIAS(MP); \
+                if (0) { const int qpos = d.qpos0 + 32 * qg + r32, kp0 = d.kpos0 + 64 * t; \
                     if (d.qpos0 + 32 * qg - (kp0 + 63) >= 128) { const float c = tab[256]; _Pragma("unroll") for (int i = 0; i < 16; ++i) { S0[MP][i] += c; S1[MP][i] += c; } } \
                     else { _Pragma("unroll") for (int i = 0; i < 16; ++i) { int dd = qpos - (kp0 + crow(i, hi)); int d0 = min(max(dd, -128), 128), d1 = min(max(dd - 32, -128), 128); S0[MP][i] += tab[d0 + 128]; S1[MP][i] += tab[d1 + 128]; } } } \
                 if (valid < 64) { _Pragma("unroll") for (int i = 0; i < 16; ++i) { const int k = crow(i, hi); if (k >= valid) S0[MP][i] = NEG_BIG; if (k + 32 >= valid) S1[MP][i] = NEG_BIG; } } } while (0)
@@ -379,21 +407,52 @@
 #define AT_VLOAD() do { _Pragma("unroll") for (int j_ = 0; j_ < 8; ++j_) { vfr[2 * j_] = vtr(Vt + vroff + (j_ & 1) * 4096 + (j_ >> 1) * 1024); vfr[2 * j_ + 1] = vtr(Vt + vroff + (j_ & 1) * 4096 + (j_ >> 1) * 1024 + 512); } } while (0)
 #define SBAR() __builtin_amdgcn_sched_barrier(0)
             float sa, sb; bf16x8 Pf[4]; s16x4 vfr[16];
-            AT_QK(0);
+            { f32x16 negm_;
+#pragma unroll
+              for (int i = 0; i < 16; ++i) negm_[i] = -mref[0];
+#pragma unroll
+              for (int st = 0; st < NSTEP; ++st) {
+                  const bf16x8 q_ = QFRAG(0, st);
+                  const bf16x8 ka_ = (WIDE && st >= 2) ? *(const LAS bf16x8*)(Kt + kroff + (st * 16) * 2) : kf0[2 * st], kb_ = (WIDE && st >= 2) ? *(const LAS bf16x8*)(Kt + kroff + 32 * KPITCH + (st * 16) * 2) : kf0[2 * st + 1];
+                  if (st == 0) { S0[0] = MFMA32(ka_, q_, negm_); S1[0] = MFMA32(kb_, q_, negm_); }
+                  else { S0[0] = MFMA32(ka_, q_, S0[0]); S1[0] = MFMA32(kb_, q_, S1[0]); } }
+              if (BIAS) AT_BIAS(0);
+              if (0) { const int qpos = d.qpos0 + 32 * qg + r32, kp0 = d.kpos0 + 64 * t;
+                  if (d.qpos0 + 32 * qg - (kp0 + 63) >= 128) { const float c = tab[256];
+#pragma unroll
+                      for (int i = 0; i < 16; ++i) { S0[0][i] += c; S1[0][i] += c; } }
+                  else {
+#pragma unroll
+                      for (int i = 0; i < 16; ++i) { int dd = qpos - (kp0 + crow(i, hi)); int d0 = min(max(dd, -128), 128), d1 = min(max(dd - 32, -128), 128); S0[0][i] += tab[d0 + 128]; S1[0][i] += tab[d1 + 128]; } } }
+              if (valid < 64) {
+#pragma unroll
+                  for (int i = 0; i < 16; ++i) { const int k = crow(i, hi); if (k >= valid) S0[0][i] = NEG_BIG; if (k + 32 >= valid) S1[0][i] = NEG_BIG; } } }
             if (!started) AT_SLOW(0);
             if (NMAP == 2) {
                 constexpr int M1 = NMAP - 1;
-                bf16x8 kf1[4]; f32x16 negm1;
-#pragma unroll
-                for (int st = 0; st < 2; ++st) { kf1[2 * st] = *(const LAS bf16x8*)(Kt + kroff + (32 + st * 16) * 2); kf1[2 * st + 1] = *(const LAS bf16x8*)(Kt + kroff + 32 * KPITCH + (32 + st * 16) * 2); }
+                bf16x8 kf1[4]; f32x16 negm1; bf16x8 wka = kf1[0], wkb = kf1[0];
+                bf16x8 wq = wka;
+                if (WIDE) { wka = *(const LAS bf16x8*)(Kt + kroff); wkb = *(const LAS bf16x8*)(Kt + kroff + 32 * KPITCH); wq = QFRAG(M1, 0); }
+                if (!WIDE) {
+#pragma unroll
+                for (int st = 0; st < 2; ++st) { kf1[2 * st] = *(const LAS bf16x8*)(Kt + kroff + (32 + st * 16) * 2); kf1[2 * st + 1] = *(const LAS bf16x8*)(Kt + kroff + 32 * KPITCH + (32 + st * 16) * 2); } }
 #pragma unroll
                 for (int i = 0; i < 16; ++i) negm1[i] = -mref[M1];
                 sa = 0.f; sb = 0.f;
                 SBAR();
 #pragma unroll
                 for (int g = 0; g < 4; ++g) {
+                    if (WIDE) {
+                        bf16x8 na_ = wka, nb_ = wkb;
+                        if (g < 3) { na_ = *(const LAS bf16x8*)(Kt + kroff + ((g + 1) * 16) * 2); nb_ = *(const LAS bf16x8*)(Kt + kroff + 32 * KPITCH + ((g + 1) * 16) * 2); }
+                        bf16x8 nq_ = wq;
+                        if (g < 3) nq_ = QFRAG(M1, (g + 1) % NSTEP);
+                        if (g == 0) { S0[M1] = MFMA32(wka, wq, negm1); S1[M1] = MFMA32(wkb, wq, negm1); }
+                        else { S0[M1] = MFMA32(wka, wq, S0[M1]); S1[M1] = MFMA32(wkb, wq, S1[M1]); }
+                        wka = na_; wkb = nb_; wq = nq_;
+                    } else {
                     if (g == 0) S0[M1] = MFMA32(kf1[0], qf[M1][0], negm1); else if (g == 1) S1[M1] = MFMA32(kf1[1], qf[M1][0], negm1);
-                    else if (g == 2) S0[M1] = MFMA32(kf1[2], qf[M1][1], S0[M1]); else S1[M1] = MFMA32(kf1[3], qf[M1][1], S1[M1]);
+                    else if (g == 2) S0[M1] = MFMA32(kf1[2], qf[M1][1], S0[M1]); else S1[M1] = MFMA32(kf1[3], qf[M1][1], S1[M1]); }
                     SBAR();
 #pragma unroll
                     for (int i = 4 * g; i < 4 * g + 4; ++i) { S0[0][i] = __builtin_amdgcn_exp2f(S0[0][i]); S1[0][i] = __builtin_amdgcn_exp2f(S1[0][i]); }
@@ -401,6 +460,7 @@
                     else sa = sum8_s(sa, S0[0][4 * g], S0[0][4 * g + 1], S0[0][4 * g + 2], S0[0][4 * g + 3], S1[0][4 * g], S1[0][4 * g + 1], S1[0][4 * g + 2], S1[0][4 * g + 3]);
                     SBAR();
                 }
+                if (WIDE) AT_BIAS(M1);
                 if (valid < 64) {
 #pragma unroll
                     for (int i = 0; i < 16; ++i) { const int k = crow(i, hi); if (k >= valid) S0[M1][i] = NEG_BIG; if (k + 32 >= valid) S1[M1][i] = NEG_BIG; } }
@@ -425,10 +485,15 @@
                 }
                 if (started && __any(!(sa + sb <= 256.0f))) { AT_QK(M1); AT_SLOW(M1); AT_EXPSUM(M1); }
                 lsum[M1] += sa + sb;
-                AT_CVT(M1);
-                SBAR();
-#pragma unroll
-                for (int j = 0; j < 8; ++j) O[M1][j & 1] = MFMA32(AT_VF(j), Pf[j >> 1], O[M1][j & 1]);
+#pragma unroll
+                for (int k = 0; k < 4; ++k) {
+                    const f32x16& sx = (k < 2) ? S0[M1] : S1[M1]; const int b = 8 * (k & 1);
+                    const u32x4 w_ = {cvtpk(sx[b], sx[b + 1]), cvtpk(sx[b + 2], sx[b + 3]), cvtpk(sx[b + 4], sx[b + 5]), cvtpk(sx[b + 6], sx[b + 7])};
+                    Pf[k] = __builtin_bit_cast(bf16x8, w_);
+                    SBAR();
+                    O[M1][0] = MFMA32(AT_VF(2 * k), Pf[k], O[M1][0]); O[M1][1] = MFMA32(AT_VF(2 * k + 1), Pf[k], O[M1][1]);
+                    SBAR();
+                }
             } else {
 #pragma unroll
                 for (int j = 0; j < 8; ++j) O[0][j & 1] = MFMA32(AT_VF(j), Pf[j >> 1], O[0][j & 1]);
@@ -439,8 +504,10 @@
 #undef AT_VF
 #undef AT_VLOAD
 #undef SBAR
+#undef AT_BIAS
             started = true;
 #undef AT_QK
+        }
         }
     }
 #undef AT_ISSUE
@@ -451,7 +518,7 @@
         for (int mp = 0; mp < NMAP; ++mp) mref[mp] = NEG_BIG;
     }
     const ldsp cw = lds + COMB_OFF + qg * COMB_WAVE;
-    if (ks == 1 && qg < d.nqg) {
+    if (!WIDE && ks == 1 && qg < d.nqg) {
 #pragma unroll
         for (int mp = 0; mp < NMAP; ++mp) {
 #pragma unroll
@@ -462,6 +529,21 @@
         }
     }
     __syncthreads();
+    if (WIDE) {
+#pragma unroll
+        for (int mp = 0; mp < NMAP; ++mp) {
+            const float fin = 1.0f / xhalf_sum(lsum[mp]); const int row = qoff0 + 32 * mp + r32;
+#pragma unroll
+            for (int db = 0; db < 2; ++db)
+#pragma unroll
+                for (int g4 = 0; g4 < 4; ++g4) {
+                    const int d0 = 32 * db + 8 * g4 + 4 * hi;
+                    const u32x2 gw = *(const u32x2*)(d.gate + (size_t)row * ZLD + d0);
+                    const float y0 = O[mp][db][4 * g4] * fin * bf_lo(gw.x), y1 = O[mp][db][4 * g4 + 1] * fin * bf_hi(gw.x), y2 = O[mp][db][4 * g4 + 2] * fin * bf_lo(gw.y), y3 = O[mp][db][4 * g4 + 3] * fin * bf_hi(gw.y);
+                    *(u32x2*)(d.y + (size_t)row * 1024 + d0) = (u32x2){cvtpk(y0, y1), cvtpk(y2, y3)};
+                }
+        }
+    } else
     if (ks == 0 && qg < d.nqg) {
         float linv[NMAP];
 #pragma unroll
@@ -483,7 +565,8 @@
 #pragma unroll
                 for (int i = 0; i < 16; ++i) { const float o = O[0][db][i] * i1 - O[NMAP - 1][db][i] * i2; O[0][db][i] = o; ss += o * o; }
             ss = xhalf_sum(ss);
-            fin = __builtin_amdgcn_rsqf(ss * (1.0f / 64.0f) + 1e-5f) * oml;
+            int sel_ = lsel; asm volatile("" : "+s"(sel_));
+            fin = __builtin_amdgcn_rsqf(ss * (1.0f / 64.0f) + 1e-5f) * ((sel_ == 0) ? 0.8f : 0.6444909324090307f);
         } else fin = linv[0];
         const int row = 32 * qg + r32;
         if (row < d.nq) {
@@ -501,6 +584,8 @@
         }
     }
 }
+#undef KC
+#undef QFRAG
 using namespace pg8;
 constexpr size_t WS_CTL = WSO_CTL, CTL_BYTES = 1u << 20, WS_SSQ0 = WSO_SSQ0, WS_ROPE = WSO_ROPE, WS_WIN = WSO_WIN, WS_WOUT = WSO_WOUT, WS_XB = WSO_XB, WS_YMIX = WSO_YMIX, WS_X1 = WSO_X1, WS_Z = WSO_Z, WS_END = WSO_END;
 static_assert((size_t)MROWS * 1024 * 2 <= 36u * (1u << 20) && (size_t)MROWS * 1024 * 4 <= 68u * (1u << 20) && (size_t)MROWS * 4096 * 2 <= 132u * (1u << 20), "ws map");
@@ -590,7 +675,7 @@
             const float lam_init = (l == 0) ? 0.2f : 0.35550906759096927f;
             float d1 = 0.f, d2 = 0.f;
             for (int i = 0; i < 32; ++i) { d1 += args.in[12][l * 32 + i] * args.in[13][l * 32 + i]; d2 += args.in[14][l * 32 + i] * args.in[15][l * 32 + i]; }
-            const float lam = __expf(d1) - __expf(d2) + lam_init, oml = 1.0f - lam_init;
+            const float lam = __int_as_float(__builtin_amdgcn_readfirstlane(__float_as_int(__expf(d1) - __expf(d2) + lam_init))), dummy_oml_ = 0.f; const int oml = l;
             const float* subg = args.in[16] + l * 64;
             volatile LAS int* misc = (volatile LAS int*)(lds + MISC_OFF);
             constexpr int N_SI = 16, N_PC = 512, N_SC = 64, N_PA = 1024, N_SA = 128, N_CV = 130, N_SO = 4, N_TOT = N_SI + N_PC + N_SC + N_PA + N_SA + N_CV + N_SO;
@@ -606,7 +691,7 @@
                 __syncthreads();
                 int ui = misc[0]; ui = __builtin_amdgcn_readfirstlane(ui);
                 if (ui >= N_TOT) break;
-                AU d; d.kc = nullptr; d.vc = nullptr; d.cp = 0; d.ntc = 0; d.lastv = 64; d.nqg = 4; d.tlo1 = 0; d.thi1 = -1; d.qpos0 = 0; d.kpos0 = 0;
+                AU d; d.tabsrc = nullptr; d.kc = nullptr; d.vc = nullptr; d.cp = 0; d.ntc = 0; d.lastv = 64; d.nqg = 4; d.tlo1 = 0; d.thi1 = -1; d.qpos0 = 0; d.kpos0 = 0;
                 int kind;
                 int idx = ui;
                 if (idx < 16) kind = 5; else if (idx < 256) { kind = 0; idx -= 16; } else if (idx < 320) { kind = 1; idx -= 256; } else if (idx < 448) { kind = 3; idx -= 320; } else if (idx < 450) { kind = 4; idx = 128 + (idx - 448); }
@@ -665,10 +750,10 @@
                         d.kz = Z + r0 * ZLD + 512 + 64 * h; d.vz = Z + r0 * ZLD + 1024 + 64 * h; d.lastv = 16; d.nqg = 1; d.tlo0 = 0; d.thi0 = 8; d.qpos0 = 512; d.kpos0 = 0;
                         d.gate = Z + r0 * ZLD + 1536 + 64 * h; d.y = YMIX + r0 * 1024 + 64 * h;
                     }
-                    if (tid < 257) ((LAS float*)(lds + TAB_OFF))[tid] = args.in[10][(size_t)(l * 8 + h) * 257 + tid] * LOG2E;
+                    d.tabsrc = args.in[10] + (size_t)(l * 8 + h) * 257;
 
 #ifndef NO_ATTN1
-                    attn_unit<1>(d, lds, 0.f, 0.f, nullptr);
+                    attn_unit<1>(d, lds, 0.f, 0, nullptr);
 #endif
 
                 } else {
@@ -735,7 +820,7 @@
 #endif
 
             if (l == 1 && wave == 0 && bx < MROWS - NPROMPT) {
-                int ln_ = threadIdx.x & 63; asm volatile("" : "+v"(ln_));
+                int ln_ = threadIdx.x; asm volatile("" : "+v"(ln_)); ln_ &= 63;
                 const int lane = ln_;
                 const int m = NPROMPT + bx; const float rs = __builtin_amdgcn_rsqf(SSQ2[m] * (1.0f / 1024.0f) + 1e-6f);
 #pragma unroll
```

New measurement: 1.427 ms. About the same (-1.3%).
